# Kernel optimization log

Measured on AMD Instinct MI355X. Metric: run time of the kernel, lower is better.

Reference implementation:

```python
"""Hybrid autoregressive decoder trunk: DEPTH layers, each
  x -> x + 1/2 * postnorm(SwiGLU(prenorm(x)))      macaron half-step FFN 1
    -> x + postnorm(HybridMixer(prenorm(x)))       parallel head groups (Hymba style)
    -> x + 1/2 * postnorm(SwiGLU(prenorm(x)))      macaron half-step FFN 2
HybridMixer: one combined input projection whose columns are partitioned among
  A) S5 complex-diagonal state-space groups (32 groups x 16 channels, 64 complex states per group,
     ZOH discretisation, associative scan over positions), Re(C s) + D u, then GELU + sigmoid GLU,
  B) gated DeltaNet heads (6 x 128) with short causal depthwise conv on q/k/v, per-head decay,
     chunked WY form, gated RMSNorm output,
  C) causal dilated sliding-window attention heads (6 x 128); every head evaluates the branches
     (window, dilation) = (128,1), (512,4), (2048,16) on keys gathered by stride; branch outputs are
     merged per position by their softmax denominators; a T5 relative-position bias table shared by
     all layers is added to the logits,
then per-group output normalisation, concatenation over head groups, one output projection.
Inputs: x (BATCH, SEQ, D_MODEL) float32 plus layer-stacked parameters (leading DEPTH axis) and
the shared relative-bias table (N_BUCKETS, ATTN_HEADS).
Output: (BATCH, SEQ, D_MODEL).
"""
import math
import jax
import jax.numpy as jnp
from jax import lax

D_MODEL = 2048
BATCH = 2
SEQ = 4096
DEPTH = 4

SSM_GROUPS = 32
SSM_CH = 16
SSM_STATE = 64
SSM_WIDTH = SSM_GROUPS * SSM_CH
SSM_DT_MIN = 1e-3
SSM_DT_MAX = 1e-1
DN_HEADS = 6
DN_HEAD_DIM = 128
DN_WIDTH = DN_HEADS * DN_HEAD_DIM
DN_CONV = 4
DN_CHUNK = 64
ATTN_HEADS = 6
ATTN_HEAD_DIM = 128
ATTN_WIDTH = ATTN_HEADS * ATTN_HEAD_DIM
DILATED_PAIRS = ((128, 1), (512, 4), (2048, 16))
ATTN_BLOCK = 128
N_BUCKETS = 32
REL_MAX_DIST = 2048
D_MIX = SSM_WIDTH + DN_WIDTH + ATTN_WIDTH
IN_SPLITS = (SSM_WIDTH, ATTN_WIDTH, ATTN_WIDTH, ATTN_WIDTH, 3 * DN_WIDTH, DN_WIDTH, DN_HEADS, DN_HEADS)
N_IN_COLS = SSM_WIDTH + 3 * ATTN_WIDTH + 4 * DN_WIDTH + 2 * DN_HEADS
D_FF = 5632
NORM_EPS = 1e-6
NEG_INF = -1e30


def rms_norm(x, gain):
    xf = x.astype(jnp.float32)
    y = xf * lax.rsqrt(jnp.mean(xf * xf, axis=-1, keepdims=True) + NORM_EPS)
    return (y * gain.astype(jnp.float32)).astype(x.dtype)


def l2_normalize(x):
    return x * lax.rsqrt(jnp.sum(x * x, axis=-1, keepdims=True) + NORM_EPS)


def swiglu(h, w_gate, w_up, w_down):
    return (jax.nn.silu(h @ w_gate) * (h @ w_up)) @ w_down


def causal_depthwise_conv(x, w):
    k_width, channels = w.shape
    return lax.conv_general_dilated(x, w[:, None, :], window_strides=(1,), padding=((k_width - 1, 0),),
                                    dimension_numbers=('NWC', 'WIO', 'NWC'), feature_group_count=channels)


def s5_layer(u, lam_re, lam_im, b_re, b_im, c_re, c_im, d_skip, log_dt, glu_w, glu_b):
    bsz, seq, _ = u.shape
    f32 = jnp.float32
    uf = u.astype(f32).reshape(bsz, seq, SSM_GROUPS, SSM_CH)
    lam = lax.complex(lam_re.astype(f32), lam_im.astype(f32))
    dt = jnp.exp(log_dt.astype(f32))[:, None]
    lam_bar = jnp.exp(lam * dt)
    b = lax.complex(b_re.astype(f32), b_im.astype(f32))
    b_bar = ((lam_bar - 1.0) / lam)[..., None] * b
    c = lax.complex(c_re.astype(f32), c_im.astype(f32))
    bu = jnp.einsum('gpc,bsgc->bsgp', b_bar, uf.astype(jnp.complex64))
    a = jnp.broadcast_to(lam_bar, bu.shape)

    def combine(e1, e2):
        a1, b1 = e1
        a2, b2 = e2
        return a1 * a2, a2 * b1 + b2

    _, states = lax.associative_scan(combine, (a, bu), axis=1)
    y = jnp.einsum('gcp,bsgp->bsgc', c, states).real + d_skip.astype(f32).reshape(SSM_GROUPS, SSM_CH) * uf
    y = jax.nn.gelu(y.reshape(bsz, seq, SSM_WIDTH))
    return y * jax.nn.sigmoid(y @ glu_w.astype(f32) + glu_b.astype(f32))


def to_chunks(t, chunk):
    bsz, seq, heads = t.shape[:3]
    t = t.reshape(bsz, seq // chunk, chunk, heads, *t.shape[3:])
    return jnp.moveaxis(t, 3, 1)


def gated_delta_rule(q, k, v, g, beta):
    bsz, seq, heads, dk = q.shape
    dv = v.shape[-1]
    q = to_chunks(q * dk ** -0.5, DN_CHUNK)
    k, v = to_chunks(k, DN_CHUNK), to_chunks(v, DN_CHUNK)
    g, beta = to_chunks(g, DN_CHUNK), to_chunks(beta, DN_CHUNK)
    gc = jnp.cumsum(g, axis=-1)
    idx = jnp.arange(DN_CHUNK)
    causal = idx[:, None] >= idx[None, :]
    strict = idx[:, None] > idx[None, :]
    decay = jnp.exp(jnp.where(causal, gc[..., :, None] - gc[..., None, :], NEG_INF))
    k_beta = k * beta[..., None]
    a_mat = jnp.where(strict, jnp.einsum('bhnck,bhnek->bhnce', k_beta, k) * decay, 0.0)
    eye = jnp.eye(DN_CHUNK, dtype=jnp.float32)
    t_inv = lax.linalg.triangular_solve(eye + a_mat, jnp.broadcast_to(eye, a_mat.shape),
                                        left_side=True, lower=True, unit_diagonal=True)
    u = jnp.einsum('bhnce,bhnev->bhncv', t_inv, v * beta[..., None])
    w = jnp.einsum('bhnce,bhnek->bhnck', t_inv, k_beta * jnp.exp(gc)[..., None])
    attn = jnp.einsum('bhnck,bhnek->bhnce', q, k) * decay
    q_dec = q * jnp.exp(gc)[..., None]
    k_tail = k * jnp.exp(gc[..., -1:] - gc)[..., None]
    chunk_decay = jnp.exp(gc[..., -1])
    xs = tuple(jnp.moveaxis(t, 2, 0) for t in (q_dec, k_tail, u, w, attn, chunk_decay))

    def step(state, inp):
        qd, kt, un, wn, an, dec = inp
        v_new = un - jnp.einsum('bhck,bhkv->bhcv', wn, state)
        o = jnp.einsum('bhck,bhkv->bhcv', qd, state) + jnp.einsum('bhce,bhev->bhcv', an, v_new)
        state = state * dec[..., None, None] + jnp.einsum('bhck,bhcv->bhkv', kt, v_new)
        return state, o

    state0 = jnp.zeros((bsz, heads, dk, dv), jnp.float32)
    _, o = lax.scan(step, state0, xs)
    o = jnp.moveaxis(o, 0, 2).reshape(bsz, heads, seq, dv)
    return jnp.swapaxes(o, 1, 2)


def t5_bucket(dist):
    max_exact = N_BUCKETS // 2
    d = jnp.maximum(dist, 1).astype(jnp.float32)
    large = max_exact + jnp.log(d / max_exact) / math.log(REL_MAX_DIST / max_exact) * (N_BUCKETS - max_exact)
    large = jnp.minimum(large.astype(jnp.int32), N_BUCKETS - 1)
    return jnp.where(dist < max_exact, dist, large)


def dilated_branch(q, k, v, rel_bias, window, dil):
    bsz, seq, heads, dh = q.shape
    blk = ATTN_BLOCK
    sub_len = seq // dil
    n_blocks = -(-sub_len // blk)
    sub_pad = n_blocks * blk

    def to_sub(t):
        t = t.astype(jnp.float32).reshape(bsz, sub_len, dil, heads, dh).transpose(0, 2, 1, 3, 4)
        return jnp.pad(t, ((0, 0), (0, 0), (0, sub_pad - sub_len), (0, 0), (0, 0)))

    def band(t):
        tp = jnp.pad(t, ((0, 0), (0, 0), (blk, 0), (0, 0), (0, 0)))
        prev = tp[:, :, :sub_pad].reshape(bsz, dil, n_blocks, blk, heads, dh)
        cur = tp[:, :, blk:].reshape(bsz, dil, n_blocks, blk, heads, dh)
        return jnp.concatenate([prev, cur], axis=3)

    qb = to_sub(q).reshape(bsz, dil, n_blocks, blk, heads, dh) * dh ** -0.5
    kb = band(to_sub(k))
    vb = band(to_sub(v))
    rel = blk + jnp.arange(blk)[:, None] - jnp.arange(2 * blk)[None, :]
    key_idx = jnp.arange(n_blocks)[:, None] * blk + jnp.arange(2 * blk)[None, :] - blk
    valid = ((rel >= 0) & (rel <= window // dil))[None] & (key_idx >= 0)[:, None, :]
    bias = jnp.moveaxis(rel_bias.astype(jnp.float32)[t5_bucket(jnp.maximum(rel, 0) * dil)], -1, 0)
    logits = jnp.einsum('bgnqhd,bgnkhd->bhgnqk', qb, kb) + bias[None, :, None, None]
    logits = jnp.where(valid[None, None, None], logits, NEG_INF)
    m = jnp.max(logits, axis=-1, keepdims=True)
    p = jnp.exp(logits - m)
    s = jnp.sum(p, axis=-1, keepdims=True)
    o = jnp.einsum('bhgnqk,bgnkhd->bgnqhd', p / s, vb)
    lse = (m + jnp.log(s))[..., 0].reshape(bsz, heads, dil, sub_pad)[..., :sub_len]
    o = o.reshape(bsz, dil, sub_pad, heads, dh)[:, :, :sub_len].transpose(0, 2, 1, 3, 4).reshape(bsz, seq, heads, dh)
    lse = lse.transpose(0, 3, 2, 1).reshape(bsz, seq, heads)
    return o, lse


def dilated_attention(q, k, v, rel_bias):
    outs, lses = [], []
    for window, dil in DILATED_PAIRS:
        o, lse = dilated_branch(q, k, v, rel_bias, window, dil)
        outs.append(o)
        lses.append(lse)
    weights = jax.nn.softmax(jnp.stack(lses, axis=0), axis=0)
    return jnp.einsum('gbsh,gbshd->bshd', weights, jnp.stack(outs, axis=0))


def hybrid_mixer(h, w_in, w_out, ssm_lambda_re, ssm_lambda_im, ssm_b_re, ssm_b_im, ssm_c_re, ssm_c_im,
                 ssm_d, ssm_log_dt, ssm_glu_w, ssm_glu_b, ssm_out_gain, dn_conv_w, dn_a_log, dn_dt_bias,
                 dn_norm_gain, attn_out_gain, rel_bias):
    bsz, seq, _ = h.shape
    f32 = jnp.float32
    proj = h @ w_in
    cuts = [sum(IN_SPLITS[:i + 1]) for i in range(len(IN_SPLITS) - 1)]
    u_ssm, a_q, a_k, a_v, dn_qkv, dn_z, dn_a, dn_b = jnp.split(proj, cuts, axis=-1)

    y_ssm = rms_norm(s5_layer(u_ssm, ssm_lambda_re, ssm_lambda_im, ssm_b_re, ssm_b_im, ssm_c_re, ssm_c_im,
                              ssm_d, ssm_log_dt, ssm_glu_w, ssm_glu_b), ssm_out_gain)

    qkv = jax.nn.silu(causal_depthwise_conv(dn_qkv, dn_conv_w)).astype(f32)
    d_q, d_k, d_v = [t.reshape(bsz, seq, DN_HEADS, DN_HEAD_DIM) for t in jnp.split(qkv, 3, axis=-1)]
    d_q, d_k = l2_normalize(d_q), l2_normalize(d_k)
    beta = jax.nn.sigmoid(dn_b.astype(f32))
    g = -jnp.exp(dn_a_log.astype(f32)) * jax.nn.softplus(dn_a.astype(f32) + dn_dt_bias.astype(f32))
    o_dn = gated_delta_rule(d_q, d_k, d_v, g, beta)
    o_dn = rms_norm(o_dn, dn_norm_gain) * jax.nn.silu(dn_z.astype(f32).reshape(bsz, seq, DN_HEADS, DN_HEAD_DIM))
    y_dn = o_dn.reshape(bsz, seq, DN_WIDTH)

    at_q, at_k, at_v = [t.reshape(bsz, seq, ATTN_HEADS, ATTN_HEAD_DIM) for t in (a_q, a_k, a_v)]
    o_at = dilated_attention(at_q, at_k, at_v, rel_bias).reshape(bsz, seq, ATTN_WIDTH)
    y_at = rms_norm(o_at, attn_out_gain)

    mix = jnp.concatenate([y_ssm.astype(h.dtype), y_dn.astype(h.dtype), y_at.astype(h.dtype)], axis=-1)
    return mix @ w_out


def setup_inputs(seed: int = 0) -> dict:
    key = jax.random.key(seed)
    ks = jax.random.split(key, 24)
    f32 = jnp.float32

    def nrm(k, shape, scale):
        return scale * jax.random.normal(k, shape, f32)

    x = jax.random.normal(ks[0], (BATCH, SEQ, D_MODEL), f32)
    norm_gains = 1.0 + nrm(ks[1], (DEPTH, 6, D_MODEL), 0.05)
    ffn_w_gate = nrm(ks[2], (DEPTH, 2, D_MODEL, D_FF), D_MODEL ** -0.5)
    ffn_w_up = nrm(ks[3], (DEPTH, 2, D_MODEL, D_FF), D_MODEL ** -0.5)
    ffn_w_down = nrm(ks[4], (DEPTH, 2, D_FF, D_MODEL), D_FF ** -0.5)
    w_in = nrm(ks[5], (DEPTH, D_MODEL, N_IN_COLS), D_MODEL ** -0.5)
    w_out = nrm(ks[6], (DEPTH, D_MIX, D_MODEL), D_MIX ** -0.5)
    n_idx = jnp.arange(SSM_STATE, dtype=f32)
    ssm_lambda_re = -0.5 + nrm(ks[7], (DEPTH, SSM_GROUPS, SSM_STATE), 0.01)
    ssm_lambda_im = math.pi * n_idx + nrm(ks[8], (DEPTH, SSM_GROUPS, SSM_STATE), 0.01)
    ssm_b_re = nrm(ks[9], (DEPTH, SSM_GROUPS, SSM_STATE, SSM_CH), (2 * SSM_CH) ** -0.5)
    ssm_b_im = nrm(ks[10], (DEPTH, SSM_GROUPS, SSM_STATE, SSM_CH), (2 * SSM_CH) ** -0.5)
    ssm_c_re = nrm(ks[11], (DEPTH, SSM_GROUPS, SSM_CH, SSM_STATE), (2 * SSM_STATE) ** -0.5)
    ssm_c_im = nrm(ks[12], (DEPTH, SSM_GROUPS, SSM_CH, SSM_STATE), (2 * SSM_STATE) ** -0.5)
    ssm_d = nrm(ks[13], (DEPTH, SSM_WIDTH), 1.0)
    ssm_log_dt = jax.random.uniform(ks[14], (DEPTH, SSM_GROUPS), f32, math.log(SSM_DT_MIN), math.log(SSM_DT_MAX))
    ssm_glu_w = nrm(ks[15], (DEPTH, SSM_WIDTH, SSM_WIDTH), SSM_WIDTH ** -0.5)
    ssm_glu_b = nrm(ks[16], (DEPTH, SSM_WIDTH), 0.02)
    ssm_out_gain = 1.0 + nrm(ks[17], (DEPTH, SSM_WIDTH), 0.05)
    dn_conv_w = nrm(ks[18], (DEPTH, DN_CONV, 3 * DN_WIDTH), DN_CONV ** -0.5)
    dn_a_log = jnp.log(jax.random.uniform(ks[19], (DEPTH, DN_HEADS), f32, 1.0, 16.0))
    dt = jnp.exp(jax.random.uniform(ks[20], (DEPTH, DN_HEADS), f32, math.log(1e-3), math.log(1e-1)))
    dn_dt_bias = dt + jnp.log(-jnp.expm1(-dt))
    dn_norm_gain = 1.0 + nrm(ks[21], (DEPTH, DN_HEAD_DIM), 0.05)
    attn_out_gain = 1.0 + nrm(ks[22], (DEPTH, ATTN_WIDTH), 0.05)
    rel_bias = nrm(ks[23], (N_BUCKETS, ATTN_HEADS), 0.5)
    return {'x': x, 'norm_gains': norm_gains, 'ffn_w_gate': ffn_w_gate, 'ffn_w_up': ffn_w_up,
            'ffn_w_down': ffn_w_down, 'w_in': w_in, 'w_out': w_out,
            'ssm_lambda_re': ssm_lambda_re, 'ssm_lambda_im': ssm_lambda_im,
            'ssm_b_re': ssm_b_re, 'ssm_b_im': ssm_b_im, 'ssm_c_re': ssm_c_re, 'ssm_c_im': ssm_c_im,
            'ssm_d': ssm_d, 'ssm_log_dt': ssm_log_dt, 'ssm_glu_w': ssm_glu_w, 'ssm_glu_b': ssm_glu_b,
            'ssm_out_gain': ssm_out_gain, 'dn_conv_w': dn_conv_w, 'dn_a_log': dn_a_log,
            'dn_dt_bias': dn_dt_bias, 'dn_norm_gain': dn_norm_gain, 'attn_out_gain': attn_out_gain,
            'rel_bias': rel_bias}


def reference(x, norm_gains, ffn_w_gate, ffn_w_up, ffn_w_down, w_in, w_out,
              ssm_lambda_re, ssm_lambda_im, ssm_b_re, ssm_b_im, ssm_c_re, ssm_c_im,
              ssm_d, ssm_log_dt, ssm_glu_w, ssm_glu_b, ssm_out_gain, dn_conv_w, dn_a_log,
              dn_dt_bias, dn_norm_gain, attn_out_gain, rel_bias):
    for l in range(DEPTH):
        gains = norm_gains[l]
        h = rms_norm(x, gains[0])
        x = x + 0.5 * rms_norm(swiglu(h, ffn_w_gate[l, 0], ffn_w_up[l, 0], ffn_w_down[l, 0]), gains[1])
        h = rms_norm(x, gains[2])
        mix = hybrid_mixer(h, w_in[l], w_out[l], ssm_lambda_re[l], ssm_lambda_im[l], ssm_b_re[l], ssm_b_im[l],
                           ssm_c_re[l], ssm_c_im[l], ssm_d[l], ssm_log_dt[l], ssm_glu_w[l], ssm_glu_b[l],
                           ssm_out_gain[l], dn_conv_w[l], dn_a_log[l], dn_dt_bias[l], dn_norm_gain[l],
                           attn_out_gain[l], rel_bias)
        x = x + rms_norm(mix, gains[3])
        h = rms_norm(x, gains[4])
        x = x + 0.5 * rms_norm(swiglu(h, ffn_w_gate[l, 1], ffn_w_up[l, 1], ffn_w_down[l, 1]), gains[5])
    return x
```

## Files before the change

### kernel.hip

```cpp
#include <hip/hip_runtime.h>
#include <cstdio>
#include <cstdint>
namespace pg8 {
#define PG8_LAS __attribute__((address_space(3)))
typedef unsigned short bf16_t;
typedef short bf16x8 __attribute__((ext_vector_type(8)));
typedef float f32x4 __attribute__((ext_vector_type(4)));
typedef unsigned u32x4 __attribute__((ext_vector_type(4)));
constexpr int BM = 256, BK = 64, HALF = 128, HTB = HALF * BK * 2  , STAGE_BYTES = 8 * HTB, NXCD = 8, WGM = 8;

__host__ __device__ __forceinline__ int lds_byte(int r, int c) { const int st = (r >> 4) * 2 + (c >> 5), rr = r & 15, cc = c & 31, ob = rr * 64 + cc * 2; return st * 1024 + (ob ^ (((ob >> 9) & 1) << 5)); }
__host__ __device__ __forceinline__ void stage_rc(int b, int& R, int& C) { const int st = b / 1024, sb = b % 1024, swz = sb ^ (((sb >> 9) & 1) << 5); R = (st >> 1) * 16 + swz / 64; C = (st & 1) * 32 + (swz % 64) / 2; }
__host__ __device__ __forceinline__ int perm32(int rho) { const int n = rho >> 4, i = rho & 15; return 8 * (i >> 2) + 4 * n + (i & 3); }

struct Unit { int pm, pn; };
struct Gemm { const bf16_t* A; const bf16_t* Bt; int M, N, K; };

struct StaticOrder {
    int nM, nN, nwg, G, c;
    __host__ __device__ void init(int M, int N, int G_, int c_) { nM = M / BM; nN = N / BM; nwg = nM * nN; G = G_; c = c_; }
    __host__ __device__ bool next(int i, Unit& u) const {
        const long L = (long)i * G + c; if (L >= nwg) return false;
        int wgid = (int)L; { const int q = nwg / NXCD, r = nwg % NXCD, xcd = wgid % NXCD, off = wgid / NXCD; wgid = (xcd < r ? xcd * (q + 1) : r * (q + 1) + (xcd - r) * q) + off; }
        const int nig = WGM * nN, gid = wgid / nig, fm = gid * WGM, gsz = (nM - fm) < WGM ? (nM - fm) : WGM;
        u.pm = fm + ((wgid % nig) % gsz); u.pn = (wgid % nig) / gsz; return true;
    }
    __device__ __forceinline__ void a_ready(const Unit&) const {}
    __device__ __forceinline__ void done(const Unit&) const {}
};

typedef float f32x2c __attribute__((ext_vector_type(2))); typedef __bf16 bf16x2c __attribute__((ext_vector_type(2)));
__device__ __forceinline__ unsigned cvt_pk_bf16(float lo, float hi) { const f32x2c v = {lo, hi}; return __builtin_bit_cast(unsigned, __builtin_convertvector(v, bf16x2c)); }
struct EpiF32 {
    static constexpr bool PERM = false, AFTER_DRAIN = false;
    float* C; int ldc;
    __device__ __forceinline__ void operator()(const f32x4 (&acc)[2][2][4][2], const Unit& u, int wr, int wc, int fr, int fq) const {
        const int row0 = u.pm * BM + wr * 64 + fr, col0 = u.pn * BM + wc * 32 + 4 * fq;
#pragma unroll
        for (int ai = 0; ai < 2; ++ai)
#pragma unroll
            for (int m = 0; m < 4; ++m) { float* rowp = C + (size_t)(row0 + ai * HALF + m * 16) * ldc + col0;
#pragma unroll
                for (int bj = 0; bj < 2; ++bj)
#pragma unroll
                    for (int n = 0; n < 2; ++n) *(f32x4*)(rowp + bj * HALF + n * 16) = acc[ai][bj][m][n]; }
    }
};
struct EpiBf16P {
    static constexpr bool PERM = true, AFTER_DRAIN = false;
    bf16_t* O; int ldc;
    __device__ __forceinline__ void operator()(const f32x4 (&acc)[2][2][4][2], const Unit& u, int wr, int wc, int fr, int fq) const {
        const int row0 = u.pm * BM + wr * 64 + fr, col0 = u.pn * BM + wc * 32 + 8 * fq;
#pragma unroll
        for (int ai = 0; ai < 2; ++ai)
#pragma unroll
            for (int m = 0; m < 4; ++m) { bf16_t* rowp = O + (size_t)(row0 + ai * HALF + m * 16) * ldc + col0;
#pragma unroll
                for (int bj = 0; bj < 2; ++bj) { const f32x4 v0 = acc[ai][bj][m][0], v1 = acc[ai][bj][m][1];
                    u32x4 w; w.x = cvt_pk_bf16(v0[0], v0[1]); w.y = cvt_pk_bf16(v0[2], v0[3]); w.z = cvt_pk_bf16(v1[0], v1[1]); w.w = cvt_pk_bf16(v1[2], v1[3]);
                    *(u32x4*)(rowp + bj * HALF) = w; } }
    }
};
struct EpiSwiGLU {
    static constexpr bool PERM = true, AFTER_DRAIN = false;
    bf16_t* O; int ldc;
    __device__ __forceinline__ static float silu_mul(float g, float u) { return g * u * __builtin_amdgcn_rcpf(1.0f + __builtin_amdgcn_exp2f(-1.44269504089f * g)); }
    __device__ __forceinline__ void operator()(const f32x4 (&acc)[2][2][4][2], const Unit& u, int wr, int wc, int fr, int fq) const {
        const int row0 = u.pm * BM + wr * 64 + fr, col0 = u.pn * HALF + wc * 32 + 8 * fq;
#pragma unroll
        for (int ai = 0; ai < 2; ++ai)
#pragma unroll
            for (int m = 0; m < 4; ++m) { bf16_t* rowp = O + (size_t)(row0 + ai * HALF + m * 16) * ldc + col0;
                const f32x4 g0 = acc[ai][0][m][0], g1 = acc[ai][0][m][1], u0 = acc[ai][1][m][0], u1 = acc[ai][1][m][1];
                u32x4 w; w.x = cvt_pk_bf16(silu_mul(g0[0], u0[0]), silu_mul(g0[1], u0[1])); w.y = cvt_pk_bf16(silu_mul(g0[2], u0[2]), silu_mul(g0[3], u0[3]));
                w.z = cvt_pk_bf16(silu_mul(g1[0], u1[0]), silu_mul(g1[1], u1[1])); w.w = cvt_pk_bf16(silu_mul(g1[2], u1[2]), silu_mul(g1[3], u1[3]));
                *(u32x4*)rowp = w; }
    }
};

template <class Epi, class Sched, bool ALIGN_EPI = false, bool SP2 = false>
__device__ __forceinline__ void gemm_phase(PG8_LAS unsigned char* lds, const Gemm g, const Sched& S, const Epi& E, int tid_in) {
    const int tid = tid_in, wid = __builtin_amdgcn_readfirstlane(tid >> 6), lane = tid & 63, wr = wid >> 2, wc = wid & 3, fr = lane & 15, fq = lane >> 4;
    const int K = g.K, nt = K / BK;
    unsigned voffA[2], voffB[2];
#pragma unroll
    for (int i = 0; i < 2; ++i) { int R, C; stage_rc(tid * 16 + i * 8192, R, C); const int Rb = Epi::PERM ? ((R & ~31) + perm32(R & 31)) : R;
        voffA[i] = (unsigned)(R * K + C) * 2u; voffB[i] = (unsigned)(Rb * K + C) * 2u; }
    const size_t kstep = (size_t)(BK * 2);
    const size_t hstep = (size_t)HALF * K * 2;
    const size_t tstep = 2 * hstep;
    const unsigned ldsw = (unsigned)wid * 1024u;
    const int aoff = lds_byte(wr * 64 + fr, fq * 8), boff = lds_byte(wc * 32 + fr, fq * 8);
#define PG8_SA(b, h) (((b) * 2 + (h)) * HTB)
#define PG8_SB(b, h) ((4 + (b) * 2 + (h)) * HTB)
#define PG8_STAGE(bufoff, gbase, voff) do { _Pragma("unroll") for (int _i = 0; _i < 2; ++_i) \
        __builtin_amdgcn_global_load_lds((const unsigned*)((const char*)(gbase) + (voff)[_i]), (PG8_LAS unsigned*)(lds + (bufoff) + ldsw + _i * 8192), 16, 0, 0); } while (0)
#define PG8_LDA(dst, b, h) do { _Pragma("unroll") for (int m = 0; m < 4; ++m) _Pragma("unroll") for (int k = 0; k < 2; ++k) dst[m][k] = *(const PG8_LAS bf16x8*)(lds + PG8_SA(b, h) + aoff + m * 2048 + k * 1024); } while (0)
#define PG8_LDB(dst, b, h) do { _Pragma("unroll") for (int n = 0; n < 2; ++n) _Pragma("unroll") for (int k = 0; k < 2; ++k) dst[n][k] = *(const PG8_LAS bf16x8*)(lds + PG8_SB(b, h) + boff + n * 2048 + k * 1024); } while (0)
#define PG8_MMA(ai, bj, At, Bt) do { __builtin_amdgcn_s_setprio(1); _Pragma("unroll") for (int m = 0; m < 4; ++m) _Pragma("unroll") for (int n = 0; n < 2; ++n) _Pragma("unroll") for (int k = 0; k < 2; ++k) \
        acc[ai][bj][m][n] = __builtin_amdgcn_mfma_f32_16x16x32_bf16(Bt[n][k], At[m][k], acc[ai][bj][m][n], 0, 0, 0); __builtin_amdgcn_s_setprio(0); } while (0)
#define PG8_WAIT_V(n) asm volatile("s_waitcnt vmcnt(" #n ")" ::: "memory")
#define PG8_WAIT_L(n) asm volatile("s_waitcnt lgkmcnt(" #n ")" ::: "memory")
#define PG8_BAR __builtin_amdgcn_s_barrier()
#define PG8_SCHED __builtin_amdgcn_sched_barrier(0)
    Unit cur, nxt; int ui = 0;
    if (!S.next(0, cur)) return;
    f32x4 acc[2][2][4][2];
#pragma unroll
    for (int a = 0; a < 2; ++a)
#pragma unroll
        for (int b = 0; b < 2; ++b)
#pragma unroll
            for (int m = 0; m < 4; ++m)
#pragma unroll
                for (int n = 0; n < 2; ++n) acc[a][b][m][n] = (f32x4){0.f, 0.f, 0.f, 0.f};
    bf16x8 At[4][2], B0[2][2], B1[2][2];
    const char* cA = (const char*)g.A + (size_t)cur.pm * tstep; const char* cB = (const char*)g.Bt + (size_t)cur.pn * tstep;
    S.a_ready(cur);
    if constexpr (SP2) {
        PG8_STAGE(PG8_SB(0, 0), cB, voffB); PG8_STAGE(PG8_SB(0, 1), cB + hstep, voffB); PG8_STAGE(PG8_SA(0, 0), cA, voffA); PG8_STAGE(PG8_SA(0, 1), cA + hstep, voffA);
        if (wr == 1) PG8_BAR;
        PG8_WAIT_V(2); PG8_BAR;
        PG8_STAGE(PG8_SB(1, 0), cB + kstep, voffB); PG8_STAGE(PG8_SA(1, 0), cA + kstep, voffA); PG8_STAGE(PG8_SB(1, 1), cB + hstep + kstep, voffB);
        PG8_WAIT_V(6); PG8_BAR;
    } else {
        PG8_STAGE(PG8_SB(0, 0), cB, voffB); PG8_STAGE(PG8_SA(0, 0), cA, voffA); PG8_STAGE(PG8_SB(0, 1), cB + hstep, voffB); PG8_STAGE(PG8_SA(0, 1), cA + hstep, voffA);
        if (wr == 1) PG8_BAR;
        PG8_WAIT_V(4); PG8_BAR;
        PG8_STAGE(PG8_SB(1, 0), cB + kstep, voffB); PG8_STAGE(PG8_SA(1, 0), cA + kstep, voffA); PG8_STAGE(PG8_SB(1, 1), cB + hstep + kstep, voffB);
        PG8_WAIT_V(6); PG8_BAR;
    }
    for (;;) {
        const bool has_next = S.next(ui + 1, nxt);
        const char* nA = has_next ? (const char*)g.A + (size_t)nxt.pm * tstep : cA; const char* nB = has_next ? (const char*)g.Bt + (size_t)nxt.pn * tstep : cB;
        for (int t = 0; t < nt; t += 2) {
            const bool last = (t == nt - 2);
            const char* a1 = cA + (size_t)(t + 1) * kstep;
            const char* a2 = last ? nA : cA + (size_t)(t + 2) * kstep; const char* b2 = last ? nB : cB + (size_t)(t + 2) * kstep;
            const char* a3 = a2 + kstep; const char* b3 = b2 + kstep;
            if (last && has_next) S.a_ready(nxt);
            if constexpr (SP2) {
            PG8_LDB(B0, 0, 0); PG8_LDB(B1, 0, 1); PG8_SCHED; PG8_LDA(At, 0, 0); PG8_STAGE(PG8_SA(1, 1), a1 + hstep, voffA);
            PG8_WAIT_V(8); PG8_WAIT_L(0); PG8_BAR; PG8_MMA(0, 0, At, B0); PG8_MMA(0, 1, At, B1); PG8_BAR; PG8_SCHED;
            PG8_LDA(At, 0, 1); PG8_STAGE(PG8_SB(0, 0), b2, voffB); PG8_STAGE(PG8_SB(0, 1), b2 + hstep, voffB); PG8_STAGE(PG8_SA(0, 0), a2, voffA);
            PG8_WAIT_V(8); PG8_WAIT_L(0); PG8_BAR; PG8_MMA(1, 0, At, B0); PG8_MMA(1, 1, At, B1); PG8_BAR; PG8_SCHED;
            PG8_LDB(B0, 1, 0); PG8_LDB(B1, 1, 1); PG8_SCHED; PG8_LDA(At, 1, 0); PG8_STAGE(PG8_SA(0, 1), a2 + hstep, voffA);
            PG8_WAIT_V(8); PG8_WAIT_L(0); PG8_BAR; PG8_MMA(0, 0, At, B0); PG8_MMA(0, 1, At, B1); PG8_BAR; PG8_SCHED;
            PG8_LDA(At, 1, 1); PG8_STAGE(PG8_SB(1, 0), b3, voffB); PG8_STAGE(PG8_SB(1, 1), b3 + hstep, voffB); PG8_STAGE(PG8_SA(1, 0), a3, voffA);
            PG8_WAIT_V(8); PG8_WAIT_L(0); PG8_BAR; PG8_MMA(1, 0, At, B0); PG8_MMA(1, 1, At, B1); PG8_BAR; PG8_SCHED;
            } else {
            PG8_LDB(B0, 0, 0); PG8_SCHED; PG8_LDA(At, 0, 0); PG8_STAGE(PG8_SA(1, 1), a1 + hstep, voffA);
            PG8_WAIT_L(8); PG8_BAR; PG8_WAIT_L(0); PG8_MMA(0, 0, At, B0); PG8_BAR; PG8_SCHED;
            PG8_LDB(B1, 0, 1); PG8_STAGE(PG8_SB(0, 0), b2, voffB);
            PG8_BAR; PG8_WAIT_L(0); PG8_MMA(0, 1, At, B1); PG8_BAR;
            PG8_LDA(At, 0, 1); PG8_STAGE(PG8_SA(0, 0), a2, voffA);
            PG8_BAR; PG8_WAIT_L(0); PG8_MMA(1, 0, At, B0); PG8_BAR; PG8_SCHED;
            PG8_STAGE(PG8_SB(0, 1), b2 + hstep, voffB);
            PG8_WAIT_V(6); PG8_BAR; PG8_MMA(1, 1, At, B1); PG8_BAR;
            PG8_LDB(B0, 1, 0); PG8_SCHED; PG8_LDA(At, 1, 0); PG8_STAGE(PG8_SA(0, 1), a2 + hstep, voffA);
            PG8_WAIT_L(8); PG8_BAR; PG8_WAIT_L(0); PG8_MMA(0, 0, At, B0); PG8_BAR; PG8_SCHED;
            PG8_LDB(B1, 1, 1); PG8_STAGE(PG8_SB(1, 0), b3, voffB);
            PG8_BAR; PG8_WAIT_L(0); PG8_MMA(0, 1, At, B1); PG8_BAR;
            PG8_LDA(At, 1, 1); PG8_STAGE(PG8_SA(1, 0), a3, voffA);
            PG8_BAR; PG8_WAIT_L(0); PG8_MMA(1, 0, At, B0); PG8_BAR; PG8_SCHED;
            PG8_STAGE(PG8_SB(1, 1), b3 + hstep, voffB);
            PG8_WAIT_V(6); PG8_BAR; PG8_MMA(1, 1, At, B1); PG8_BAR;
            }
        }
        if constexpr (ALIGN_EPI) { if (wr == 0) PG8_BAR; }
        if constexpr (!Epi::AFTER_DRAIN) { E(acc, cur, wr, wc, fr, fq); S.done(cur); }
        if (!has_next) break;
#pragma unroll
        for (int a = 0; a < 2; ++a)
#pragma unroll
            for (int b = 0; b < 2; ++b)
#pragma unroll
                for (int m = 0; m < 4; ++m)
#pragma unroll
                    for (int n = 0; n < 2; ++n) acc[a][b][m][n] = (f32x4){0.f, 0.f, 0.f, 0.f};
        cur = nxt; cA = nA; cB = nB; ++ui;
        if constexpr (ALIGN_EPI) { if (wr == 1) PG8_BAR; }
    }
    PG8_WAIT_V(0);
    if constexpr (!ALIGN_EPI) { if (wr == 0) PG8_BAR; }
    PG8_BAR;
    if constexpr (Epi::AFTER_DRAIN) { E.fused(acc, cur, wr, wc, fr, fq, lds, wid, lane); S.done(cur); }
#undef PG8_SA
#undef PG8_SB
#undef PG8_STAGE
#undef PG8_LDA
#undef PG8_LDB
#undef PG8_MMA
#undef PG8_WAIT_V
#undef PG8_WAIT_L
#undef PG8_BAR
#undef PG8_SCHED
}
}

#define LAS __attribute__((address_space(3)))
typedef unsigned short bf16_t;
typedef float f32x4 __attribute__((ext_vector_type(4)));
typedef float f32x2 __attribute__((ext_vector_type(2)));
typedef unsigned u32x4 __attribute__((ext_vector_type(4)));
typedef unsigned u32x2 __attribute__((ext_vector_type(2)));
constexpr int NWAVES = 8, NTHR = 512;
constexpr int D = 2048, SEQ = 4096, M = 8192, DEPTH = 4, DFF = 5632, NGU = 2 * DFF, NIN = 5900, NINP = 6144;
constexpr int PC_SSM = 0, PC_AQ = 512, PC_AK = 1280, PC_AV = 2048, PC_DQKV = 2816, PC_DZ = 5120, PC_DA = 5888, PC_DB = 5894;
constexpr float EPS = 1e-6f;
enum { I_X = 0, I_GAINS, I_WG, I_WU, I_WD, I_WIN, I_WOUT, I_LRE, I_LIM, I_BRE, I_BIM, I_CRE, I_CIM, I_SD, I_LOGDT, I_GLUW, I_GLUB, I_SGAIN, I_CONVW, I_ALOG, I_DTB, I_DNG, I_ATG, I_RELB, N_IN };
constexpr size_t MiB = 1ull << 20;
constexpr size_t WS_CTL = 0, CTL_ZERO_BYTES = 1 * MiB;
constexpr size_t WS_WGU = 1 * MiB;
constexpr size_t WS_WD = WS_WGU + 352 * MiB;
constexpr size_t WS_WIN = WS_WD + 176 * MiB;
constexpr size_t WS_WOUT = WS_WIN + 96 * MiB;
constexpr size_t WS_WGLU = WS_WOUT + 32 * MiB;
constexpr size_t WS_X = WS_WGLU + 2 * MiB;
constexpr size_t WS_H = WS_X + 64 * MiB;
constexpr size_t WS_ACT = WS_H + 32 * MiB;
constexpr size_t WS_Y = WS_ACT + 88 * MiB;
constexpr size_t WS_PROJ = WS_Y + 64 * MiB;
constexpr size_t WS_MIX = WS_PROJ + 192 * MiB;
constexpr size_t WS_SSME = WS_MIX + 32 * MiB;
constexpr size_t WS_YG = WS_SSME + 2 * MiB;
constexpr size_t WS_YGB = WS_YG + 16 * MiB;
constexpr size_t WS_Z = WS_YGB + 8 * MiB;
constexpr size_t WS_DQ = WS_Z + 16 * MiB;
constexpr size_t WS_DK = WS_DQ + 24 * MiB;
constexpr size_t WS_DV = WS_DK + 24 * MiB;
constexpr size_t WS_DO = WS_DV + 24 * MiB;
constexpr size_t WS_DBG = WS_DO + 24 * MiB;
constexpr size_t WS_DWN = WS_DQ;
constexpr size_t WS_DQD = WS_DWN + 12 * MiB;
constexpr size_t WS_DKT = WS_DQD + 12 * MiB;
constexpr size_t WS_DAT = WS_DKT + 12 * MiB;
constexpr size_t WS_DUD = WS_DAT + 6 * MiB;
constexpr size_t WS_DCD = WS_DUD + 24 * MiB;
static_assert(WS_DCD + 1 * MiB <= WS_DO, "DN overlay");
constexpr size_t WS_AO = WS_DBG + 1 * MiB;
constexpr size_t WS_ALSE = WS_AO + 72 * MiB;
constexpr size_t WS_DSS = WS_ALSE + 1 * MiB;
constexpr size_t WS_DVN = WS_DSS + 24 * MiB;
constexpr size_t WS_END = WS_DVN + 12 * MiB;
constexpr int CW_BAR = 4096;
constexpr int LDS_BYTES = 155648, MISC_OFF = LDS_BYTES - 256;

#define XB_TMO      128
#define XB_XCNT(j)  (256  + 64 * (j))
#define XB_XSUB(j)  (1280 + 64 * (j))
#define XB_XGEN(j)  (2304 + 64 * (j))
#define XB_TOP      3328
#define XB_TOPGEN   3392
#define XCD_BAR_WORDS 3456
#define XB_SPIN_CAP (1u << 18)

__device__ __forceinline__ unsigned xb_ld(unsigned* p)              { return __hip_atomic_load(p, __ATOMIC_RELAXED, __HIP_MEMORY_SCOPE_AGENT); }
__device__ __forceinline__ unsigned xb_add(unsigned* p, unsigned v) { return __hip_atomic_fetch_add(p, v, __ATOMIC_RELAXED, __HIP_MEMORY_SCOPE_AGENT); }
__device__ __forceinline__ unsigned xb_xcc_id() { return (unsigned)__builtin_amdgcn_s_getreg((3 << 11) | 20) & 0xFu; }
#define XB_SPIN(cond, bar) do { unsigned _sp = 0; while (cond) { __builtin_amdgcn_s_sleep(1); \
    if ((++_sp & 255u) == 0u) { if (xb_ld(&(bar)[XB_TMO])) break; if (_sp > XB_SPIN_CAP) { atomicAdd(&(bar)[XB_TMO], 1u); break; } } } } while (0)

struct XcdBarrier {
    unsigned* bar; unsigned x;
    volatile LAS unsigned* st;
};

__device__ __forceinline__ XcdBarrier xcd_barrier_post(unsigned* bar, volatile LAS unsigned* st) {
    XcdBarrier b; b.bar = bar; b.x = xb_xcc_id(); b.st = st;
    if (threadIdx.x == 0) (void)xb_add(&bar[XB_XCNT(b.x)], 1u);
    return b;
}
__device__ __forceinline__ void xcd_barrier_complete(unsigned* bar, unsigned x, unsigned& nloc, unsigned& nx) {
    const unsigned G = gridDim.x * gridDim.y * gridDim.z;
    unsigned sum, cnt, mine, sp = 0u;
    for (;;) {
        sum = 0u; cnt = 0u; mine = 0u;
#pragma unroll
        for (unsigned j = 0; j < 16; ++j) { const unsigned c = xb_ld(&bar[XB_XCNT(j)]); sum += c; cnt += (c > 0u) ? 1u : 0u; mine = (j == x) ? c : mine; }
        if (sum == G) break;
        __builtin_amdgcn_s_sleep(1);
        if ((++sp & 255u) == 0u) { if (xb_ld(&bar[XB_TMO])) break; if (sp > XB_SPIN_CAP) { atomicAdd(&bar[XB_TMO], 1u); break; } }
    }
    nloc = mine > 0u ? mine : 1u; nx = cnt > 0u ? cnt : 1u;
}

__device__ __forceinline__ void xcd_barrier(const XcdBarrier& b) {
    asm volatile("s_waitcnt vmcnt(0)" ::: "memory");
    __syncthreads();
    if (threadIdx.x == 0) {
        unsigned bz_ = 0; asm volatile("" : "+s"(bz_)); unsigned* bar = b.bar + bz_;
        __builtin_amdgcn_s_waitcnt(0);
        unsigned nloc = b.st[0], nx = b.st[1];
        if (nloc == 0u) { xcd_barrier_complete(bar, b.x, nloc, nx); b.st[0] = nloc; b.st[1] = nx; }
        const unsigned old = xb_add(&bar[XB_XSUB(b.x)], 1u);
        const unsigned gen = old / nloc;
        if (old + 1u == (gen + 1u) * nloc) {
            __builtin_amdgcn_fence(__ATOMIC_RELEASE, "agent");
            asm volatile("s_waitcnt vmcnt(0)" ::: "memory");
            const unsigned og = xb_add(&bar[XB_TOP], 1u);
            const unsigned tg = og / nx;
            if (og + 1u == (tg + 1u) * nx) xb_add(&bar[XB_TOPGEN], 1u);
            else XB_SPIN(xb_ld(&bar[XB_TOPGEN]) == tg, bar);
            __builtin_amdgcn_fence(__ATOMIC_ACQUIRE, "agent");
            xb_add(&bar[XB_XGEN(b.x)], 1u);
            asm volatile("s_waitcnt vmcnt(0)" ::: "memory");
        } else {
            XB_SPIN(xb_ld(&bar[XB_XGEN(b.x)]) == gen, bar);
            __builtin_amdgcn_fence(__ATOMIC_ACQUIRE, "agent");
            asm volatile("s_waitcnt vmcnt(0)" ::: "memory");
        }
    }
    __syncthreads();
}

struct Args { const float* in[24]; float* out; unsigned char* ws; int ph_lo, ph_hi; };
__device__ __forceinline__ float shx(int lane, float v, int o) { return __int_as_float(__builtin_amdgcn_ds_bpermute((lane ^ o) << 2, __float_as_int(v))); }
__device__ __forceinline__ float wave_sum(int lane, float v) {
#pragma unroll
    for (int o = 1; o < 64; o <<= 1) v += shx(lane, v, o);
    return v;
}
__device__ __forceinline__ float wave_max(int lane, float v) {
#pragma unroll
    for (int o = 1; o < 64; o <<= 1) v = fmaxf(v, shx(lane, v, o));
    return v;
}
__device__ __forceinline__ unsigned pk2(float lo, float hi) { return pg8::cvt_pk_bf16(lo, hi); }
__device__ __forceinline__ float bf_lo(unsigned w) { return __uint_as_float(w << 16); }
__device__ __forceinline__ float bf_hi(unsigned w) { return __uint_as_float(w & 0xffff0000u); }
__device__ __forceinline__ float sigmoidf_(float x) { return 1.0f / (1.0f + expf(-x)); }
__device__ __forceinline__ float siluf_(float x) { return x / (1.0f + expf(-x)); }
#define LDS_WAIT() asm volatile("s_waitcnt lgkmcnt(0)" ::: "memory")

__device__ __forceinline__ void transpose_item(const float* W, int ldw, int k0, int ns0, int nvalid, bf16_t* WT, int K, int nd0, LAS float* scr, int lane, bool vec4) {
    if (vec4) { const int c4 = lane & 7, kr = lane >> 3;
#pragma unroll
        for (int i = 0; i < 8; ++i) { const int kk = 8 * i + kr; const f32x4 v = *(const f32x4*)(W + (size_t)(k0 + kk) * ldw + ns0 + 4 * c4);
            scr[kk * 33 + 4 * c4] = v.x; scr[kk * 33 + 4 * c4 + 1] = v.y; scr[kk * 33 + 4 * c4 + 2] = v.z; scr[kk * 33 + 4 * c4 + 3] = v.w; } }
    else { const int c = lane & 31;
#pragma unroll 8
        for (int i = 0; i < 32; ++i) { const int kk = 2 * i + (lane >> 5); scr[kk * 33 + c] = (c < nvalid) ? W[(size_t)(k0 + kk) * ldw + ns0 + c] : 0.f; } }
    LDS_WAIT(); asm volatile("" ::: "memory");
    const int c8 = lane & 7;
#pragma unroll
    for (int j = 0; j < 4; ++j) { const int n = (lane >> 3) + 8 * j; const LAS float* s = scr + (8 * c8) * 33 + n;
        u32x4 o; o.x = pk2(s[0 * 33], s[1 * 33]); o.y = pk2(s[2 * 33], s[3 * 33]); o.z = pk2(s[4 * 33], s[5 * 33]); o.w = pk2(s[6 * 33], s[7 * 33]);
        *(u32x4*)(WT + (size_t)(nd0 + n) * K + k0 + 8 * c8) = o; }
    LDS_WAIT(); asm volatile("" ::: "memory");
}
__device__ __forceinline__ void rmsnorm_row_bf16(const float* xrow, const float* gain, bf16_t* orow, int lane) {
    f32x4 v[8]; float ss = 0.f;
#pragma unroll
    for (int j = 0; j < 8; ++j) { v[j] = ((const f32x4*)xrow)[lane + 64 * j]; ss += (v[j].x * v[j].x + v[j].y * v[j].y) + (v[j].z * v[j].z + v[j].w * v[j].w); }
    const float r = rsqrtf(wave_sum(lane, ss) * (1.f / D) + EPS);
#pragma unroll
    for (int j = 0; j < 8; ++j) { const f32x4 g = ((const f32x4*)gain)[lane + 64 * j]; u32x2 w; w.x = pk2(v[j].x * r * g.x, v[j].y * r * g.y); w.y = pk2(v[j].z * r * g.z, v[j].w * r * g.w);
        ((u32x2*)orow)[lane + 64 * j] = w; }
}
constexpr int CV_GU = 2 * 352 * 32, CV_D = 2 * 64 * 88, CV_IN = 192 * 32, CV_OUT = 64 * 32, CV_GLU = 16 * 8, CV_ITEMS = CV_GU + CV_D + CV_IN + CV_OUT + CV_GLU;
__device__ __forceinline__ void convert_item(const Args& a, unsigned char* ws, int L, int it, LAS float* scr, int lane) {
    int r = it;
    if (r < CV_GU) { const int mi = L * 2 + r / (352 * 32), q = r % (352 * 32), kb = q / 352, ng = q % 352, nd0 = 32 * ng, pn = nd0 >> 8, wi = nd0 & 255, bj = wi >> 7, i = wi & 127;
        const float* W = (bj ? a.in[I_WU] : a.in[I_WG]) + (size_t)mi * D * DFF;
        transpose_item(W, DFF, 64 * kb, 128 * pn + i, 32, (bf16_t*)(ws + WS_WGU) + (size_t)mi * NGU * D, D, nd0, scr, lane, true); return; }
    r -= CV_GU;
    if (r < CV_D) { const int mi = L * 2 + r / (64 * 88), q = r % (64 * 88), kb = q / 64, ng = q % 64;
        transpose_item(a.in[I_WD] + (size_t)mi * DFF * D, D, 64 * kb, 32 * ng, 32, (bf16_t*)(ws + WS_WD) + (size_t)mi * D * DFF, DFF, 32 * ng, scr, lane, true); return; }
    r -= CV_D;
    if (r < CV_IN) { const int kb = r / 192, ng = r % 192; int nv = NIN - 32 * ng; nv = nv > 32 ? 32 : (nv < 0 ? 0 : nv);
        transpose_item(a.in[I_WIN] + (size_t)L * D * NIN, NIN, 64 * kb, 32 * ng, nv, (bf16_t*)(ws + WS_WIN) + (size_t)L * NINP * D, D, 32 * ng, scr, lane, nv == 32); return; }
    r -= CV_IN;
    if (r < CV_OUT) { const int kb = r / 64, ng = r % 64;
        transpose_item(a.in[I_WOUT] + (size_t)L * D * D, D, 64 * kb, 32 * ng, 32, (bf16_t*)(ws + WS_WOUT) + (size_t)L * D * D, D, 32 * ng, scr, lane, true); return; }
    r -= CV_OUT;
    { const int kb = r / 16, ng = r % 16;
        transpose_item(a.in[I_GLUW] + (size_t)L * 512 * 512, 512, 64 * kb, 32 * ng, 32, (bf16_t*)(ws + WS_WGLU) + (size_t)L * 512 * 512, 512, 32 * ng, scr, lane, true); }
}
__device__ __forceinline__ void p0_prologue(const Args& a, unsigned char* ws, LAS unsigned char* lds, int blk, int G, int tid) {
    const int lane = tid & 63, wave = __builtin_amdgcn_readfirstlane(tid >> 6), gw = blk * NWAVES + wave, ngw = G * NWAVES;
    LAS float* scr = (LAS float*)(lds + wave * 16384);
    for (int it = gw; it < CV_ITEMS; it += ngw) convert_item(a, ws, 0, it, scr, lane);
    for (int m = gw; m < M; m += ngw) rmsnorm_row_bf16(a.in[I_X] + (size_t)m * D, a.in[I_GAINS], (bf16_t*)(ws + WS_H) + (size_t)m * D, lane);
}
constexpr int CW_Q = 8192, CW_DONE = 8192 + 64 * 8;
__device__ __forceinline__ void conv_slot(const Args& a, unsigned char* ws, int L, int slot, unsigned target, LAS unsigned char* lds, volatile LAS unsigned* MISC, int tid) {
    if (L >= DEPTH) return;
    const int lane = tid & 63, wave = __builtin_amdgcn_readfirstlane(tid >> 6);
    unsigned* q = (unsigned*)(ws + WS_CTL) + CW_Q + 64 * L; unsigned* dn = (unsigned*)(ws + WS_CTL) + CW_DONE + 64 * slot;
    LAS float* scr = (LAS float*)(lds + wave * 16384);
    __syncthreads();
    if (target && tid == 0) __hip_atomic_fetch_add(dn, 1u, __ATOMIC_RELAXED, __HIP_MEMORY_SCOPE_AGENT);
    for (;;) {
        if (tid == 0) { unsigned base = 0xffffffffu;
            if (!target || __hip_atomic_load(dn, __ATOMIC_RELAXED, __HIP_MEMORY_SCOPE_AGENT) < target) base = __hip_atomic_fetch_add(q, 8u, __ATOMIC_RELAXED, __HIP_MEMORY_SCOPE_AGENT);
            MISC[16] = base; }
        __syncthreads();
        const unsigned base = MISC[16];
        __syncthreads();
        if (base >= (unsigned)CV_ITEMS) break;
        const int it = (int)base + wave;
        if (it < CV_ITEMS) convert_item(a, ws, L, it, scr, lane);
    }
}

__device__ __forceinline__ void bf8_to_f32(const u32x4 w, float (&o)[8]) { o[0] = bf_lo(w.x); o[1] = bf_hi(w.x); o[2] = bf_lo(w.y); o[3] = bf_hi(w.y); o[4] = bf_lo(w.z); o[5] = bf_hi(w.z); o[6] = bf_lo(w.w); o[7] = bf_hi(w.w); }
template <bool SRC_F32, bool DST_F32>
__device__ __forceinline__ void thin_phase(const void* xsrc, void* xdst, const bf16_t* y, const float* gpost, float scale, const float* gpre, bf16_t* h, int blk, int G, int tid) {
    const int lane = tid & 63, wave = __builtin_amdgcn_readfirstlane(tid >> 6), gw = blk * NWAVES + wave, ngw = G * NWAVES;
    for (int m = gw; m < M; m += ngw) {
        float yv[4][8], xv[4][8]; float ss = 0.f;
#pragma unroll
        for (int j = 0; j < 4; ++j) { bf8_to_f32(((const u32x4*)(y + (size_t)m * D))[lane + 64 * j], yv[j]);
            if (SRC_F32) { const f32x4 a0 = ((const f32x4*)((const float*)xsrc + (size_t)m * D))[(lane + 64 * j) * 2], a1 = ((const f32x4*)((const float*)xsrc + (size_t)m * D))[(lane + 64 * j) * 2 + 1];
                xv[j][0] = a0.x; xv[j][1] = a0.y; xv[j][2] = a0.z; xv[j][3] = a0.w; xv[j][4] = a1.x; xv[j][5] = a1.y; xv[j][6] = a1.z; xv[j][7] = a1.w; }
            else bf8_to_f32(((const u32x4*)((const bf16_t*)xsrc + (size_t)m * D))[lane + 64 * j], xv[j]);
#pragma unroll
            for (int i = 0; i < 8; ++i) ss += yv[j][i] * yv[j][i]; }
        const float r1 = rsqrtf(wave_sum(lane, ss) * (1.f / D) + EPS) * scale; float s2 = 0.f;
#pragma unroll
        for (int j = 0; j < 4; ++j) { const f32x4 g0 = ((const f32x4*)gpost)[(lane + 64 * j) * 2], g1 = ((const f32x4*)gpost)[(lane + 64 * j) * 2 + 1]; const float gg[8] = {g0.x, g0.y, g0.z, g0.w, g1.x, g1.y, g1.z, g1.w};
#pragma unroll
            for (int i = 0; i < 8; ++i) { xv[j][i] += yv[j][i] * r1 * gg[i]; s2 += xv[j][i] * xv[j][i]; }
            if (DST_F32) { ((f32x4*)((float*)xdst + (size_t)m * D))[(lane + 64 * j) * 2] = (f32x4){xv[j][0], xv[j][1], xv[j][2], xv[j][3]}; ((f32x4*)((float*)xdst + (size_t)m * D))[(lane + 64 * j) * 2 + 1] = (f32x4){xv[j][4], xv[j][5], xv[j][6], xv[j][7]}; }
            else { u32x4 w; w.x = pk2(xv[j][0], xv[j][1]); w.y = pk2(xv[j][2], xv[j][3]); w.z = pk2(xv[j][4], xv[j][5]); w.w = pk2(xv[j][6], xv[j][7]); ((u32x4*)((bf16_t*)xdst + (size_t)m * D))[lane + 64 * j] = w; } }
        if (h) { const float r2 = rsqrtf(wave_sum(lane, s2) * (1.f / D) + EPS);
#pragma unroll
            for (int j = 0; j < 4; ++j) { const f32x4 g0 = ((const f32x4*)gpre)[(lane + 64 * j) * 2], g1 = ((const f32x4*)gpre)[(lane + 64 * j) * 2 + 1];
                u32x4 w; w.x = pk2(xv[j][0] * r2 * g0.x, xv[j][1] * r2 * g0.y); w.y = pk2(xv[j][2] * r2 * g0.z, xv[j][3] * r2 * g0.w); w.z = pk2(xv[j][4] * r2 * g1.x, xv[j][5] * r2 * g1.y); w.w = pk2(xv[j][6] * r2 * g1.z, xv[j][7] * r2 * g1.w);
                ((u32x4*)(h + (size_t)m * D))[lane + 64 * j] = w; } }
    }
}

__device__ __forceinline__ void ssm_lambda(const Args& a, int l, int g, int p, float& ar, float& ai, float& cr, float& ci) {
    const float lr = a.in[I_LRE][(l * 32 + g) * 64 + p], li = a.in[I_LIM][(l * 32 + g) * 64 + p], dt = expf(a.in[I_LOGDT][l * 32 + g]);
    const float x = lr * dt, yy = li * dt; float sn, cs; sincosf(yy, &sn, &cs); const float mag = expf(x);
    ar = mag * cs; ai = mag * sn;
    const float sh = sinf(0.5f * yy); const float er = expm1f(x) * cs - 2.f * sh * sh, ei = ai;
    const float den = 1.f / (lr * lr + li * li); cr = (er * lr + ei * li) * den; ci = (ei * lr - er * li) * den;
}
__device__ __forceinline__ void ssm_local(const Args& a, unsigned char* ws, int l, int blk, int G, int tid, LAS unsigned char* lds) {
    const int lane = tid & 63, wave = __builtin_amdgcn_readfirstlane(tid >> 6), gw = blk * NWAVES + wave, ngw = G * NWAVES;
    const bf16_t* proj = (const bf16_t*)(ws + WS_PROJ); f32x2* E = (f32x2*)(ws + WS_SSME);
    LAS f32x4* ubuf = (LAS f32x4*)(lds + wave * 4096);
    for (int wu = gw; wu < 4096; wu += ngw) {
        const int b = wu >> 11, g = (wu >> 6) & 31, ch = wu & 63;
        const bf16_t* up = proj + (size_t)(b * SEQ + ch * 64) * NINP + PC_SSM + g * 16;
        const u32x4 ub0 = *(const u32x4*)(up + (size_t)lane * NINP), ub1 = *(const u32x4*)(up + (size_t)lane * NINP + 8);
        float ar, ai, cr, ci; ssm_lambda(a, l, g, lane, ar, ai, cr, ci);
        float bbr[16], bbi[16];
        { const f32x4* br = (const f32x4*)(a.in[I_BRE] + ((size_t)(l * 32 + g) * 64 + lane) * 16); const f32x4* bi = (const f32x4*)(a.in[I_BIM] + ((size_t)(l * 32 + g) * 64 + lane) * 16);
#pragma unroll
          for (int q = 0; q < 4; ++q) { const f32x4 x = br[q], y = bi[q];
#pragma unroll
              for (int e = 0; e < 4; ++e) { bbr[4 * q + e] = cr * x[e] - ci * y[e]; bbi[4 * q + e] = cr * y[e] + ci * x[e]; } } }
        { float t0[8], t1[8]; bf8_to_f32(ub0, t0); bf8_to_f32(ub1, t1);
          ubuf[lane * 4 + 0] = (f32x4){t0[0], t0[1], t0[2], t0[3]}; ubuf[lane * 4 + 1] = (f32x4){t0[4], t0[5], t0[6], t0[7]}; ubuf[lane * 4 + 2] = (f32x4){t1[0], t1[1], t1[2], t1[3]}; ubuf[lane * 4 + 3] = (f32x4){t1[4], t1[5], t1[6], t1[7]}; }
        LDS_WAIT(); asm volatile("" ::: "memory");
        float sr = 0.f, si = 0.f;
#pragma unroll 4
        for (int t = 0; t < 64; ++t) { float bur = 0.f, bui = 0.f;
#pragma unroll
            for (int q = 0; q < 4; ++q) { const f32x4 u = ubuf[t * 4 + q];
#pragma unroll
                for (int e = 0; e < 4; ++e) { bur += bbr[4 * q + e] * u[e]; bui += bbi[4 * q + e] * u[e]; } }
            const float nr = ar * sr - ai * si + bur, ni = ar * si + ai * sr + bui; sr = nr; si = ni;
        }
        E[(size_t)wu * 64 + lane] = (f32x2){sr, si};
        LDS_WAIT(); asm volatile("" ::: "memory");
    }
}
__device__ __forceinline__ float gelu_tanh(float y) { return 0.5f * y * (1.0f + tanhf(0.7978845608028654f * (y + 0.044715f * y * y * y))); }
constexpr int SSM_WLDS = 4096 + 8 * 65 * 8 + 16 * 65 * 8;
__device__ __forceinline__ void ssm_final_unit(const Args& a, unsigned char* ws, int l, int wu, LAS unsigned char* wlds, int lane) {
    const bf16_t* proj = (const bf16_t*)(ws + WS_PROJ); const f32x2* E = (const f32x2*)(ws + WS_SSME);
    float* YG = (float*)(ws + WS_YG); bf16_t* YGB = (bf16_t*)(ws + WS_YGB);
    LAS f32x4* ubuf = (LAS f32x4*)wlds; LAS f32x2* sbuf = (LAS f32x2*)(wlds + 4096); LAS f32x2* cbuf = sbuf + 8 * 65;
    const int b = wu >> 11, g = (wu >> 6) & 31, ch = wu & 63;
    const size_t row0 = (size_t)b * SEQ + ch * 64;
    const bf16_t* up = proj + row0 * NINP + PC_SSM + g * 16;
    const u32x4 ub0 = *(const u32x4*)(up + (size_t)lane * NINP), ub1 = *(const u32x4*)(up + (size_t)lane * NINP + 8);
    float ar, ai, cr, ci; ssm_lambda(a, l, g, lane, ar, ai, cr, ci);
    float bbr[16], bbi[16];
    { const f32x4* br = (const f32x4*)(a.in[I_BRE] + ((size_t)(l * 32 + g) * 64 + lane) * 16); const f32x4* bi = (const f32x4*)(a.in[I_BIM] + ((size_t)(l * 32 + g) * 64 + lane) * 16);
#pragma unroll
      for (int q = 0; q < 4; ++q) { const f32x4 x = br[q], y = bi[q];
#pragma unroll
          for (int e = 0; e < 4; ++e) { bbr[4 * q + e] = cr * x[e] - ci * y[e]; bbi[4 * q + e] = cr * y[e] + ci * x[e]; } } }
#pragma unroll
    for (int c = 0; c < 16; ++c) cbuf[c * 65 + lane] = (f32x2){a.in[I_CRE][((size_t)(l * 32 + g) * 16 + c) * 64 + lane], a.in[I_CIM][((size_t)(l * 32 + g) * 16 + c) * 64 + lane]};
    { float t0[8], t1[8]; bf8_to_f32(ub0, t0); bf8_to_f32(ub1, t1);
      ubuf[lane * 4 + 0] = (f32x4){t0[0], t0[1], t0[2], t0[3]}; ubuf[lane * 4 + 1] = (f32x4){t0[4], t0[5], t0[6], t0[7]}; ubuf[lane * 4 + 2] = (f32x4){t1[0], t1[1], t1[2], t1[3]}; ubuf[lane * 4 + 3] = (f32x4){t1[4], t1[5], t1[6], t1[7]}; }
    float pr = ar, pi = ai;
#pragma unroll
    for (int q = 0; q < 6; ++q) { const float nr = pr * pr - pi * pi, ni = 2.f * pr * pi; pr = nr; pi = ni; }
    float sr = 0.f, si = 0.f;
    { const f32x2* e = E + (size_t)(wu - ch) * 64 + lane;
#pragma unroll 4
      for (int m2 = 0; m2 < ch; ++m2) { const f32x2 ev = e[(size_t)m2 * 64]; const float nr = pr * sr - pi * si + ev.x, ni = pr * si + pi * sr + ev.y; sr = nr; si = ni; } }
    const int c = lane & 15, tq = lane >> 4;
    const float dsk = a.in[I_SD][l * 512 + g * 16 + c];
    LDS_WAIT(); asm volatile("" ::: "memory");
    for (int tg = 0; tg < 8; ++tg) {
#pragma unroll
        for (int tt = 0; tt < 8; ++tt) { float bur = 0.f, bui = 0.f;
#pragma unroll
            for (int q = 0; q < 4; ++q) { const f32x4 u = ubuf[(tg * 8 + tt) * 4 + q];
#pragma unroll
                for (int e = 0; e < 4; ++e) { bur += bbr[4 * q + e] * u[e]; bui += bbi[4 * q + e] * u[e]; } }
            const float nr = ar * sr - ai * si + bur, ni = ar * si + ai * sr + bui; sr = nr; si = ni;
            sbuf[tt * 65 + lane] = (f32x2){sr, si};
        }
        LDS_WAIT(); asm volatile("" ::: "memory");
        float y0 = 0.f, y1 = 0.f;
#pragma unroll 8
        for (int p = 0; p < 64; ++p) { const f32x2 cc = cbuf[c * 65 + p]; const f32x2 s0 = sbuf[tq * 65 + p], s1 = sbuf[(tq + 4) * 65 + p];
            y0 += cc.x * s0.x - cc.y * s0.y; y1 += cc.x * s1.x - cc.y * s1.y; }
        LDS_WAIT(); asm volatile("" ::: "memory");
        const float yy[2] = {y0, y1};
#pragma unroll
        for (int j = 0; j < 2; ++j) { const int t = tg * 8 + tq + 4 * j; const float u = ((LAS float*)ubuf)[t * 16 + c]; const float v = gelu_tanh(yy[j] + dsk * u);
            YG[(row0 + t) * 512 + g * 16 + c] = v; YGB[(row0 + t) * 512 + g * 16 + c] = (bf16_t)(pk2(v, 0.f) & 0xffffu); }
    }
    LDS_WAIT(); asm volatile("" ::: "memory");
}

__device__ __forceinline__ void mix_phase(const Args& a, unsigned char* ws, int l, int blk, int G, int tid) {
    const int lane = tid & 63, wave = __builtin_amdgcn_readfirstlane(tid >> 6), gw = blk * NWAVES + wave, ngw = G * NWAVES;
    const bf16_t* proj = (const bf16_t*)(ws + WS_PROJ); const float* YG = (const float*)(ws + WS_YG); const float* Z = (const float*)(ws + WS_Z);
    const float* DO = (const float*)(ws + WS_DO); const float* AO = (const float*)(ws + WS_AO); const float* ALSE = (const float*)(ws + WS_ALSE);
    bf16_t* MIX = (bf16_t*)(ws + WS_MIX);
    const float* glub = a.in[I_GLUB] + l * 512; const float* sg = a.in[I_SGAIN] + l * 512; const float* dng = a.in[I_DNG] + l * 128; const float* atg = a.in[I_ATG] + l * 768;
    for (int m = gw; m < M; m += ngw) {
        { float v[8]; float ss = 0.f; const f32x4* yp = (const f32x4*)(YG + (size_t)m * 512 + 8 * lane); const f32x4* zp = (const f32x4*)(Z + (size_t)m * 512 + 8 * lane); const f32x4* bp = (const f32x4*)(glub + 8 * lane);
#pragma unroll
          for (int q = 0; q < 2; ++q) { const f32x4 y = yp[q], z = zp[q], bb = bp[q];
#pragma unroll
              for (int e = 0; e < 4; ++e) { v[4 * q + e] = y[e] * sigmoidf_(z[e] + bb[e]); ss += v[4 * q + e] * v[4 * q + e]; } }
          const float r = rsqrtf(wave_sum(lane, ss) * (1.f / 512.f) + EPS); const f32x4* gp = (const f32x4*)(sg + 8 * lane); const f32x4 g0 = gp[0], g1 = gp[1];
          u32x4 w; w.x = pk2(v[0] * r * g0.x, v[1] * r * g0.y); w.y = pk2(v[2] * r * g0.z, v[3] * r * g0.w); w.z = pk2(v[4] * r * g1.x, v[5] * r * g1.y); w.w = pk2(v[6] * r * g1.z, v[7] * r * g1.w);
          *(u32x4*)(MIX + (size_t)m * D + 8 * lane) = w; }
#pragma unroll
        for (int h = 0; h < 6; ++h) { const f32x2 o = *(const f32x2*)(DO + (size_t)m * 768 + h * 128 + 2 * lane); const unsigned zw = *(const unsigned*)(proj + (size_t)m * NINP + PC_DZ + h * 128 + 2 * lane); const f32x2 z = {bf_lo(zw), bf_hi(zw)};
            const float r = rsqrtf(wave_sum(lane, o.x * o.x + o.y * o.y) * (1.f / 128.f) + EPS); const f32x2 g = *(const f32x2*)(dng + 2 * lane);
            *(unsigned*)(MIX + (size_t)m * D + 512 + h * 128 + 2 * lane) = pk2(o.x * r * g.x * siluf_(z.x), o.y * r * g.y * siluf_(z.y)); }
        { float oa[6][2]; float ss = 0.f;
#pragma unroll
          for (int h = 0; h < 6; ++h) { const float l0 = ALSE[(size_t)m * 8 + h], l1 = ALSE[(size_t)(M + m) * 8 + h], l2 = ALSE[(size_t)(2 * M + m) * 8 + h];
              const float mx = fmaxf(l0, fmaxf(l1, l2)); const float w0 = expf(l0 - mx), w1 = expf(l1 - mx), w2 = expf(l2 - mx), inv = 1.f / (w0 + w1 + w2);
              const f32x2 a0 = *(const f32x2*)(AO + (size_t)m * 768 + h * 128 + 2 * lane), a1 = *(const f32x2*)(AO + (size_t)(M + m) * 768 + h * 128 + 2 * lane), a2 = *(const f32x2*)(AO + (size_t)(2 * M + m) * 768 + h * 128 + 2 * lane);
              oa[h][0] = (w0 * a0.x + w1 * a1.x + w2 * a2.x) * inv; oa[h][1] = (w0 * a0.y + w1 * a1.y + w2 * a2.y) * inv; ss += oa[h][0] * oa[h][0] + oa[h][1] * oa[h][1]; }
          const float r = rsqrtf(wave_sum(lane, ss) * (1.f / 768.f) + EPS);
#pragma unroll
          for (int h = 0; h < 6; ++h) { const f32x2 g = *(const f32x2*)(atg + h * 128 + 2 * lane);
              *(unsigned*)(MIX + (size_t)m * D + 1280 + h * 128 + 2 * lane) = pk2(oa[h][0] * r * g.x, oa[h][1] * r * g.y); } }
    }
}

typedef pg8::StaticOrder GemmOrder;
typedef short bf16x8 __attribute__((ext_vector_type(8)));
__device__ __forceinline__ int kperm(int k) { return (k & ~31) + 8 * ((k & 15) >> 2) + 4 * ((k >> 4) & 1) + (k & 3); }
__device__ __forceinline__ bf16x8 pack8(const f32x4 a, const f32x4 b) { u32x4 w; w.x = pk2(a[0], a[1]); w.y = pk2(a[2], a[3]); w.z = pk2(b[0], b[1]); w.w = pk2(b[2], b[3]); return __builtin_bit_cast(bf16x8, w); }
constexpr int DP_KS = 0, DP_VS = 33024, DP_QS = 66048, DP_KB = 99072, DP_QB = 117504, DP_MISC = 135936, DP_ATL = 137216, DP_AP = 68;
__device__ __forceinline__ void dn_chunk_prep(const Args& a, unsigned char* ws, int l, int unit, LAS unsigned char* lds, int tid) {
    const int lane = tid & 63, wave = __builtin_amdgcn_readfirstlane(tid >> 6), q4 = lane >> 4, fr = lane & 15;
    const bf16_t* proj = (const bf16_t*)(ws + WS_PROJ);
    const int bh = unit >> 6, n = unit & 63, b = bh / 6, h = bh % 6, t0 = n * 64; const size_t row0 = (size_t)b * SEQ + t0;
    LAS float* ks = (LAS float*)(lds + DP_KS); LAS float* vs = (LAS float*)(lds + DP_VS); LAS float* qs = (LAS float*)(lds + DP_QS);
    LAS unsigned char* kb = lds + DP_KB; LAS unsigned char* qb = lds + DP_QB; LAS float* gcs = (LAS float*)(lds + DP_MISC); LAS float* bes = gcs + 64; LAS float* egs = gcs + 128;
    bf16_t* WN = (bf16_t*)(ws + WS_DWN) + (size_t)unit * 8192; bf16_t* QD = (bf16_t*)(ws + WS_DQD) + (size_t)unit * 8192; bf16_t* KT = (bf16_t*)(ws + WS_DKT) + (size_t)unit * 8192;
    bf16_t* AT = (bf16_t*)(ws + WS_DAT) + (size_t)unit * 4096; float* UD = (float*)(ws + WS_DUD) + (size_t)unit * 8192; float* CD = (float*)(ws + WS_DCD);
    const float* cw = a.in[I_CONVW] + (size_t)l * 4 * 2304;
    __syncthreads();
    { const int d = tid & 127, c0 = 16 * (tid >> 7); float xin[3][19], wv[3][4];
#pragma unroll
      for (int w3 = 0; w3 < 3; ++w3) { const int chn = w3 * 768 + h * 128 + d;
#pragma unroll
          for (int i = 0; i < 4; ++i) wv[w3][i] = cw[i * 2304 + chn];
#pragma unroll
          for (int i = 0; i < 19; ++i) xin[w3][i] = (t0 + c0 - 3 + i >= 0) ? __uint_as_float((unsigned)proj[(row0 + c0 - 3 + i) * NINP + PC_DQKV + chn] << 16) : 0.f; }
#pragma unroll
      for (int w3 = 0; w3 < 3; ++w3) { LAS float* dst = w3 == 0 ? qs : (w3 == 1 ? ks : vs);
#pragma unroll
          for (int c = 0; c < 16; ++c) { const float acc = wv[w3][0] * xin[w3][c] + wv[w3][1] * xin[w3][c + 1] + wv[w3][2] * xin[w3][c + 2] + wv[w3][3] * xin[w3][c + 3];
              dst[(c0 + c) * 129 + d] = acc * __builtin_amdgcn_rcpf(1.0f + __builtin_amdgcn_exp2f(-1.44269504089f * acc)); } } }
    if (wave == 0) { const size_t row = row0 + lane; const float av = __uint_as_float((unsigned)proj[row * NINP + PC_DA + h] << 16), bv = __uint_as_float((unsigned)proj[row * NINP + PC_DB + h] << 16);
        const float x = av + a.in[I_DTB][l * 6 + h]; const float sp = fmaxf(x, 0.f) + log1pf(expf(-fabsf(x))); float g = -expf(a.in[I_ALOG][l * 6 + h]) * sp;
#pragma unroll
        for (int o = 1; o < 64; o <<= 1) { const float t = __int_as_float(__builtin_amdgcn_ds_bpermute(((lane - o) & 63) << 2, __float_as_int(g))); if (lane >= o) g += t; }
        gcs[lane] = g; bes[lane] = sigmoidf_(bv); egs[lane] = expf(g); if (lane == 63) CD[unit] = expf(g); }
    __syncthreads();
    { const int c = wave * 8 + (lane >> 3), sg = lane & 7; float qv[16], kv[16]; float sq = 0.f, sk = 0.f;
#pragma unroll
      for (int i = 0; i < 16; ++i) { qv[i] = qs[c * 129 + 16 * sg + i]; kv[i] = ks[c * 129 + 16 * sg + i]; sq += qv[i] * qv[i]; sk += kv[i] * kv[i]; }
#pragma unroll
      for (int o = 1; o < 8; o <<= 1) { sq += shx(lane, sq, o); sk += shx(lane, sk, o); }
      const float qsc = rsqrtf(sq + EPS) * 0.08838834764831845f, ksc = rsqrtf(sk + EPS);
#pragma unroll
      for (int i = 0; i < 16; ++i) { qv[i] *= qsc; kv[i] *= ksc; qs[c * 129 + 16 * sg + i] = qv[i]; ks[c * 129 + 16 * sg + i] = kv[i]; }
      u32x4 w0, w1; w0.x = pk2(qv[0], qv[1]); w0.y = pk2(qv[2], qv[3]); w0.z = pk2(qv[4], qv[5]); w0.w = pk2(qv[6], qv[7]); w1.x = pk2(qv[8], qv[9]); w1.y = pk2(qv[10], qv[11]); w1.z = pk2(qv[12], qv[13]); w1.w = pk2(qv[14], qv[15]);
      *(LAS u32x4*)(qb + c * 288 + sg * 32) = w0; *(LAS u32x4*)(qb + c * 288 + sg * 32 + 16) = w1;
      w0.x = pk2(kv[0], kv[1]); w0.y = pk2(kv[2], kv[3]); w0.z = pk2(kv[4], kv[5]); w0.w = pk2(kv[6], kv[7]); w1.x = pk2(kv[8], kv[9]); w1.y = pk2(kv[10], kv[11]); w1.z = pk2(kv[12], kv[13]); w1.w = pk2(kv[14], kv[15]);
      *(LAS u32x4*)(kb + c * 288 + sg * 32) = w0; *(LAS u32x4*)(kb + c * 288 + sg * 32 + 16) = w1; }
    __syncthreads();
    { const float gl = gcs[63];
      for (int it = 0; it < 16; ++it) { const int idx = it * NTHR + tid, c = idx >> 7, d = idx & 127;
          const int p = d, blk32 = p & ~31, pp = p & 31, qq = pp >> 3, jj = pp & 7, dk = blk32 + ((jj < 4) ? 4 * qq + jj : 16 + 4 * qq + (jj - 4));
          QD[c * 128 + p] = (bf16_t)(pk2(qs[c * 129 + dk] * egs[c], 0.f) & 0xffffu); }
      for (int it = 0; it < 16; ++it) { const int idx = it * NTHR + tid, dk = idx >> 6, p = idx & 63;
          const int blk32 = p & ~31, pp = p & 31, qq = pp >> 3, jj = pp & 7, c = blk32 + ((jj < 4) ? 4 * qq + jj : 16 + 4 * qq + (jj - 4));
          KT[dk * 64 + p] = (bf16_t)(pk2(ks[c * 129 + dk] * expf(gl - gcs[c]), 0.f) & 0xffffu); } }
    __syncthreads();
    LAS float* Am = qs;
    for (int job = wave; job < 32; job += NWAVES) { const int kind = job >> 4, ti = (job >> 2) & 3, tj = job & 3;
        f32x4 acc = {0.f, 0.f, 0.f, 0.f};
        if (ti >= tj) { const LAS unsigned char* ab = (kind ? qb : kb) + (16 * ti + fr) * 288 + q4 * 16; const LAS unsigned char* bb = kb + (16 * tj + fr) * 288 + q4 * 16;
#pragma unroll
            for (int k4 = 0; k4 < 4; ++k4) acc = __builtin_amdgcn_mfma_f32_16x16x32_bf16(*(const LAS bf16x8*)(ab + k4 * 64), *(const LAS bf16x8*)(bb + k4 * 64), acc, 0, 0, 0); }
        const int e = 16 * tj + fr; const float ge = gcs[e];
#pragma unroll
        for (int r = 0; r < 4; ++r) { const int c = 16 * ti + 4 * q4 + r; const float dec = expf(fminf(gcs[c] - ge, 0.f));
            if (kind == 0) { Am[c * DP_AP + e] = (c > e) ? bes[c] * acc[r] * dec : 0.f; }
            else { *(LAS bf16_t*)(lds + DP_ATL + c * 144 + kperm(e) * 2) = (bf16_t)(pk2((c >= e) ? acc[r] * dec : 0.f, 0.f) & 0xffffu); } } }
    __syncthreads();
    { const int c = tid >> 3, pc = tid & 7; *(u32x4*)(AT + c * 64 + pc * 8) = *(const LAS u32x4*)(lds + DP_ATL + c * 144 + pc * 16); }
    if (tid < 256) { const int col = tid & 127; const bool isw = tid >= 128; float x[64]; int zoff = 0; asm volatile("" : "+v"(zoff));
        const LAS float* Amv = Am + zoff;
#pragma unroll
        for (int c = 0; c < 64; ++c) x[c] = isw ? ks[c * 129 + col] * bes[c] * egs[c] : vs[c * 129 + col] * bes[c];
#pragma unroll
        for (int c = 1; c < 64; ++c) { float s0 = x[c], s1 = 0.f, s2 = 0.f, s3 = 0.f;
#pragma unroll
            for (int e4 = 0; e4 < (c + 3) / 4; ++e4) { const f32x4 av = *(const LAS f32x4*)(Amv + c * DP_AP + 4 * e4);
                if (4 * e4 + 0 < c) s0 -= av[0] * x[4 * e4 + 0]; if (4 * e4 + 1 < c) s1 -= av[1] * x[4 * e4 + 1];
                if (4 * e4 + 2 < c) s2 -= av[2] * x[4 * e4 + 2]; if (4 * e4 + 3 < c) s3 -= av[3] * x[4 * e4 + 3]; }
            x[c] = (s0 + s1) + (s2 + s3); }
        if (!isw) { const int s8 = col >> 4, f = col & 15;
#pragma unroll
            for (int mt = 0; mt < 4; ++mt)
#pragma unroll
                for (int qq = 0; qq < 4; ++qq) *(f32x4*)(UD + ((size_t)((s8 * 4 + mt) * 64 + qq * 16 + f)) * 4) = (f32x4){x[16 * mt + 4 * qq], x[16 * mt + 4 * qq + 1], x[16 * mt + 4 * qq + 2], x[16 * mt + 4 * qq + 3]}; }
        else { const int p = kperm(col);
#pragma unroll
            for (int c = 0; c < 64; ++c) *(LAS bf16_t*)(kb + c * 288 + p * 2) = (bf16_t)(pk2(-x[c], 0.f) & 0xffffu); } }
    __syncthreads();
#pragma unroll
    for (int i = 0; i < 2; ++i) { const int pi = tid + NTHR * i, c = pi >> 4, pc = pi & 15; *(u32x4*)(WN + c * 128 + pc * 8) = *(const LAS u32x4*)(kb + c * 288 + pc * 16); }
}
constexpr int DS2_WN = 0, DS2_KT = 18432, DS2_BYTES = 38912;
__device__ __forceinline__ void dn_scan_wg2(unsigned char* ws, int bh, int half, LAS unsigned char* lds, int tid) {
    const int lane = tid & 63, wv = __builtin_amdgcn_readfirstlane(tid >> 6), s8 = half * 4 + (wv & 3), q4 = lane >> 4, fr = lane & 15; const bool cw = wv < 4;
    const f32x4 z4 = {0.f, 0.f, 0.f, 0.f};
    f32x4 S[8]; bf16x8 Sb[4];
#pragma unroll
    for (int i = 0; i < 8; ++i) S[i] = z4;
#pragma unroll
    for (int i = 0; i < 4; ++i) Sb[i] = pack8(z4, z4);
    const int r16a = tid >> 4, pc16 = tid & 15, r8a = tid >> 3, pc8 = tid & 7;
    const unsigned char* gWN = ws + WS_DWN + (size_t)bh * 64 * 16384; const unsigned char* gKT = ws + WS_DKT + (size_t)bh * 64 * 16384;
    const f32x4* gUD = (const f32x4*)(ws + WS_DUD) + ((size_t)bh * 64 * 8 + s8) * 256 + lane;
    bf16x8* gSS = (bf16x8*)(ws + WS_DSS) + ((size_t)bh * 64 * 8 + s8) * 256 + lane; bf16x8* gVN = (bf16x8*)(ws + WS_DVN) + ((size_t)bh * 64 * 8 + s8) * 128 + lane;
    u32x4 st[4]; f32x4 udn[4]; float decn;
    const float* gCD = (const float*)(ws + WS_DCD) + bh * 64;
#define DN_LOAD2(n_) do { const size_t o16 = (size_t)(n_) * 16384; \
        st[0] = *(const u32x4*)(gWN + o16 + r16a * 256 + pc16 * 16); st[1] = *(const u32x4*)(gWN + o16 + (r16a + 32) * 256 + pc16 * 16); \
        st[2] = *(const u32x4*)(gKT + o16 + r8a * 128 + pc8 * 16); st[3] = *(const u32x4*)(gKT + o16 + (r8a + 64) * 128 + pc8 * 16); \
        decn = gCD[n_]; \
        if (cw) { _Pragma("unroll") for (int mt = 0; mt < 4; ++mt) udn[mt] = gUD[(size_t)(n_) * 2048 + mt * 64]; } } while (0)
    DN_LOAD2(0);
    const LAS unsigned char* aW = lds + DS2_WN + fr * 288 + q4 * 16; const LAS unsigned char* aK = lds + DS2_KT + fr * 160 + q4 * 16;
    for (int n = 0; n < 64; ++n) {
        __syncthreads();
        *(LAS u32x4*)(lds + DS2_WN + r16a * 288 + pc16 * 16) = st[0]; *(LAS u32x4*)(lds + DS2_WN + (r16a + 32) * 288 + pc16 * 16) = st[1];
        *(LAS u32x4*)(lds + DS2_KT + r8a * 160 + pc8 * 16) = st[2]; *(LAS u32x4*)(lds + DS2_KT + (r8a + 64) * 160 + pc8 * 16) = st[3];
        f32x4 vn[4];
#pragma unroll
        for (int mt = 0; mt < 4; ++mt) vn[mt] = udn[mt];
        const float dec = decn;
        if (cw) {
#pragma unroll
        for (int i = 0; i < 4; ++i) gSS[(size_t)n * 2048 + i * 64] = Sb[i]; }
        { const int nn = n + 1 < 64 ? n + 1 : 63; DN_LOAD2(nn); }
        __syncthreads();
        if (cw) {
        bf16x8 fw[16], fk[16];
#pragma unroll
        for (int i = 0; i < 16; ++i) fw[i] = *(const LAS bf16x8*)(aW + (i >> 2) * 16 * 288 + (i & 3) * 64);
        __builtin_amdgcn_sched_barrier(0);
#pragma unroll
        for (int k4 = 0; k4 < 4; ++k4)
#pragma unroll
            for (int mt = 0; mt < 4; ++mt) vn[mt] = __builtin_amdgcn_mfma_f32_16x16x32_bf16(fw[mt * 4 + k4], Sb[k4], vn[mt], 0, 0, 0);
        __builtin_amdgcn_sched_barrier(0);
#pragma unroll
        for (int i = 0; i < 16; ++i) fk[i] = *(const LAS bf16x8*)(aK + (i >> 1) * 16 * 160 + (i & 1) * 64);
#pragma unroll
        for (int t8 = 0; t8 < 8; ++t8) S[t8] = S[t8] * dec;
        bf16x8 Vb[2]; Vb[0] = pack8(vn[0], vn[1]); Vb[1] = pack8(vn[2], vn[3]);
        gVN[(size_t)n * 1024] = Vb[0]; gVN[(size_t)n * 1024 + 64] = Vb[1];
        __builtin_amdgcn_sched_barrier(0);
#pragma unroll
        for (int k2 = 0; k2 < 2; ++k2)
#pragma unroll
            for (int t8 = 0; t8 < 8; ++t8) S[t8] = __builtin_amdgcn_mfma_f32_16x16x32_bf16(fk[t8 * 2 + k2], Vb[k2], S[t8], 0, 0, 0);
#pragma unroll
        for (int i = 0; i < 4; ++i) Sb[i] = pack8(S[2 * i], S[2 * i + 1]);
        }
    }
#undef DN_LOAD2
    __syncthreads();
}
__device__ __forceinline__ void dn_out_unit(unsigned char* ws, int unit, int tid) {
    const int lane = tid & 63, s8 = __builtin_amdgcn_readfirstlane(tid >> 6), q4 = lane >> 4, fr = lane & 15;
    const int bh = unit >> 6, n = unit & 63, b = bh / 6, h = bh % 6;
    const bf16_t* qd = (const bf16_t*)(ws + WS_DQD) + (size_t)unit * 8192 + fr * 128 + q4 * 8; const bf16_t* at = (const bf16_t*)(ws + WS_DAT) + (size_t)unit * 4096 + fr * 64 + q4 * 8;
    const bf16x8* gSS = (const bf16x8*)(ws + WS_DSS) + ((size_t)unit * 8 + s8) * 256 + lane; const bf16x8* gVN = (const bf16x8*)(ws + WS_DVN) + ((size_t)unit * 8 + s8) * 128 + lane;
    bf16x8 Sb[4], Vb[2], fq[16], fa[8];
#pragma unroll
    for (int i = 0; i < 4; ++i) Sb[i] = gSS[i * 64];
    Vb[0] = gVN[0]; Vb[1] = gVN[64];
#pragma unroll
    for (int i = 0; i < 16; ++i) fq[i] = *(const bf16x8*)(qd + (i >> 2) * 2048 + (i & 3) * 32);
#pragma unroll
    for (int i = 0; i < 8; ++i) fa[i] = *(const bf16x8*)(at + (i >> 1) * 1024 + (i & 1) * 32);
    __builtin_amdgcn_sched_barrier(0);
    f32x4 o[4]; float* DO = (float*)(ws + WS_DO);
#pragma unroll
    for (int mt = 0; mt < 4; ++mt) o[mt] = (f32x4){0.f, 0.f, 0.f, 0.f};
#pragma unroll
    for (int k4 = 0; k4 < 4; ++k4)
#pragma unroll
        for (int mt = 0; mt < 4; ++mt) o[mt] = __builtin_amdgcn_mfma_f32_16x16x32_bf16(fq[mt * 4 + k4], Sb[k4], o[mt], 0, 0, 0);
#pragma unroll
    for (int k2 = 0; k2 < 2; ++k2)
#pragma unroll
        for (int mt = 0; mt < 4; ++mt) o[mt] = __builtin_amdgcn_mfma_f32_16x16x32_bf16(fa[mt * 2 + k2], Vb[k2], o[mt], 0, 0, 0);
#pragma unroll
    for (int mt = 0; mt < 4; ++mt) { float* orow = DO + ((size_t)b * SEQ + n * 64 + 16 * mt + 4 * q4) * 768 + h * 128 + 16 * s8 + fr;
#pragma unroll
        for (int r = 0; r < 4; ++r) orow[(size_t)r * 768] = o[mt][r]; }
}

typedef short s16x4 __attribute__((ext_vector_type(4)));
constexpr int A2_K = 0, A2_V = 73728, A2_BIAS = 147456, A2_P = 288;
__device__ __forceinline__ s16x4 tr_read(const LAS unsigned char* p) { return __builtin_bit_cast(s16x4, __builtin_amdgcn_ds_read_tr16_b64_v4i16((LAS s16x4*)p)); }
__device__ __forceinline__ void attn_unit_mfma(const Args& a, unsigned char* ws, int unit, LAS unsigned char* lds, int tid) {
    const int lane = tid & 63, w = __builtin_amdgcn_readfirstlane(tid >> 6), q4 = lane >> 4, fr = lane & 15;
    const bf16_t* proj = (const bf16_t*)(ws + WS_PROJ);
    const int gi = unit / 384, rem = unit % 384, b = rem / 192, h = (rem >> 5) % 6, idx = rem & 31;
    const int dl = gi == 0 ? 1 : (gi == 1 ? 4 : 16), r = idx % dl, qb = idx / dl, i0 = qb * 128;
    float* AO = (float*)(ws + WS_AO) + (size_t)gi * M * 768; float* ALSE = (float*)(ws + WS_ALSE) + (size_t)gi * M * 8;
    LAS unsigned char* Kl = lds + A2_K; LAS unsigned char* Vl = lds + A2_V; LAS float* biasT = (LAS float*)(lds + A2_BIAS);
    __syncthreads();
    for (int it = tid; it < 256 * 16; it += NTHR) { const int kk = it >> 4, c8 = it & 15, j = i0 - 128 + kk;
        u32x4 kw = {0u, 0u, 0u, 0u}, vw = {0u, 0u, 0u, 0u};
        if (j >= 0) { const size_t row = (size_t)b * SEQ + (size_t)j * dl + r; kw = *(const u32x4*)(proj + row * NINP + PC_AK + h * 128 + 8 * c8); vw = *(const u32x4*)(proj + row * NINP + PC_AV + h * 128 + 8 * c8); }
        *(LAS u32x4*)(Kl + kk * A2_P + c8 * 16) = kw; *(LAS u32x4*)(Vl + kk * A2_P + c8 * 16) = vw; }
    if (tid < 129) { const int dist = tid * dl; int bucket;
        if (dist < 16) bucket = dist; else { const float lg = 16.f + logf((float)dist / 16.f) / 4.852030263919617f * 16.f; bucket = (int)lg; bucket = bucket > 31 ? 31 : bucket; }
        biasT[tid] = a.in[I_RELB][bucket * 6 + h]; }
    const size_t qrow = (size_t)b * SEQ + (size_t)(i0 + 16 * w + fr) * dl + r;
    bf16x8 Qf[4];
    { const bf16_t* qp = proj + qrow * NINP + PC_AQ + h * 128 + 8 * q4;
#pragma unroll
      for (int ks = 0; ks < 4; ++ks) Qf[ks] = *(const bf16x8*)(qp + 32 * ks); }
    __syncthreads();
    f32x4 sc9[9]; float mx = -1e30f;
#pragma unroll
    for (int t = 0; t < 9; ++t) { f32x4 acc = {0.f, 0.f, 0.f, 0.f}; const LAS unsigned char* kr = Kl + (16 * (w + t) + fr) * A2_P + q4 * 16;
#pragma unroll
        for (int ks = 0; ks < 4; ++ks) acc = __builtin_amdgcn_mfma_f32_16x16x32_bf16(*(const LAS bf16x8*)(kr + ks * 64), Qf[ks], acc, 0, 0, 0);
#pragma unroll
        for (int e = 0; e < 4; ++e) { const int rel = 128 + fr - 16 * t - 4 * q4 - e, kl = 16 * (w + t) + 4 * q4 + e; const bool valid = (rel >= 0) && (rel <= 128) && (i0 - 128 + kl >= 0);
            const float s = valid ? acc[e] * 0.08838834764831845f + biasT[rel < 0 ? 0 : (rel > 128 ? 128 : rel)] : -1e30f; acc[e] = s; mx = fmaxf(mx, s); }
        sc9[t] = acc; }
    mx = fmaxf(mx, shx(lane, mx, 16)); mx = fmaxf(mx, shx(lane, mx, 32));
    float sum = 0.f;
#pragma unroll
    for (int t = 0; t < 9; ++t)
#pragma unroll
        for (int e = 0; e < 4; ++e) { const float p = __expf(sc9[t][e] - mx); sc9[t][e] = p; sum += p; }
    sum += shx(lane, sum, 16); sum += shx(lane, sum, 32);
    f32x4 o[8];
#pragma unroll
    for (int dt = 0; dt < 8; ++dt) o[dt] = (f32x4){0.f, 0.f, 0.f, 0.f};
    const f32x4 z4 = {0.f, 0.f, 0.f, 0.f};
#pragma unroll
    for (int s = 0; s < 5; ++s) { const bf16x8 Pf = pack8(sc9[2 * s], s < 4 ? sc9[2 * s + 1] : z4);
        const LAS unsigned char* v0 = Vl + (16 * w + 32 * s + 4 * q4 + (fr >> 2)) * A2_P + 8 * (fr & 3); const LAS unsigned char* v1 = s < 4 ? v0 + 16 * A2_P : v0;
#pragma unroll
        for (int dt = 0; dt < 8; ++dt) { const s16x4 lo = tr_read(v0 + dt * 32), hi = tr_read(v1 + dt * 32);
            const bf16x8 Vf = {lo[0], lo[1], lo[2], lo[3], hi[0], hi[1], hi[2], hi[3]};
            o[dt] = __builtin_amdgcn_mfma_f32_16x16x32_bf16(Vf, Pf, o[dt], 0, 0, 0); } }
    const float inv = 1.f / sum;
    float* orow = AO + qrow * 768 + h * 128 + 4 * q4;
#pragma unroll
    for (int dt = 0; dt < 8; ++dt) *(f32x4*)(orow + 16 * dt) = o[dt] * inv;
    if (q4 == 0) ALSE[qrow * 8 + h] = mx + logf(sum);
}

constexpr int PH_PER_LAYER = 13, NPH = 1 + PH_PER_LAYER * DEPTH;
__global__ void __launch_bounds__(NTHR, 2) fwd_kernel(Args args) {
    extern __shared__ __attribute__((aligned(16))) unsigned char lds_raw[];
    LAS unsigned char* lds = (LAS unsigned char*)lds_raw;
    volatile LAS unsigned* MISC = (volatile LAS unsigned*)(lds + MISC_OFF);
    const int tid = threadIdx.x;
    const int G = gridDim.x, blk = blockIdx.x;
    const int lo = args.ph_lo, hi = args.ph_hi;
    unsigned char* ws = args.ws;
    if (tid < 64) MISC[tid] = 0u;
    __syncthreads();
    XcdBarrier bar; bar.bar = (unsigned*)(ws + WS_CTL) + CW_BAR; bar.x = 0; bar.st = nullptr;
    if (hi - lo > 1) bar = xcd_barrier_post((unsigned*)(ws + WS_CTL) + CW_BAR, MISC + 8);
#define IN(k) (lo <= (k) && (k) < hi)
#define FRESH() int tidl = tid; unsigned wz_ = 0; asm volatile("" : "+v"(tidl), "+s"(wz_)); unsigned char* wsl = ws + wz_
#define SEAM(k) do { if (IN(k) && IN((k) + 1)) xcd_barrier(bar); } while (0)

    if (IN(0)) { FRESH(); p0_prologue(args, wsl, lds, blk, G, tidl); }
    SEAM(0);
    for (int l = 0; l < DEPTH; ++l) {
        const int pb = 1 + PH_PER_LAYER * l;
        const float* gains = args.in[I_GAINS] + (size_t)l * 6 * D;
#pragma unroll
        for (int f = 0; f < 2; ++f) {
            const int p0 = pb + (f ? 10 : 0);
            if (IN(p0)) {
                FRESH(); pg8::Gemm g{(const bf16_t*)(wsl + WS_H), (const bf16_t*)(wsl + WS_WGU) + (size_t)(l * 2 + f) * NGU * D, M, NGU, D};
                pg8::EpiSwiGLU E{(bf16_t*)(wsl + WS_ACT), DFF};
                GemmOrder S; S.init(M, NGU, G, blk); pg8::gemm_phase<pg8::EpiSwiGLU, GemmOrder, true, true>(lds, g, S, E, tidl);
                conv_slot(args, wsl, l + 1, l * 3 + f, (unsigned)G, lds, MISC, tidl);
            }
            SEAM(p0);
            if (IN(p0 + 1)) {
                FRESH(); pg8::Gemm g{(const bf16_t*)(wsl + WS_ACT), (const bf16_t*)(wsl + WS_WD) + (size_t)(l * 2 + f) * D * DFF, M, D, DFF}; GemmOrder S; S.init(M, D, G, blk);
                pg8::EpiBf16P E{(bf16_t*)(wsl + WS_Y), D};
                pg8::gemm_phase<pg8::EpiBf16P, GemmOrder, true, true>(lds, g, S, E, tidl);
            }
            SEAM(p0 + 1);
            if (IN(p0 + 2)) {
                const bool last = (f == 1 && l == DEPTH - 1);
                if (f == 1) { FRESH(); conv_slot(args, wsl, l + 1, 15, 0u, lds, MISC, tidl); }
                FRESH(); bf16_t* X = (bf16_t*)(wsl + WS_X); const bf16_t* Yb = (const bf16_t*)(wsl + WS_Y); bf16_t* Hb = (bf16_t*)(wsl + WS_H);
                const float* gpre = f == 0 ? gains + 2 * D : (last ? gains : args.in[I_GAINS] + (size_t)(l + 1) * 6 * D); const float* gpost = gains + (f ? 5 : 1) * D;
                if (f == 0 && l == 0) thin_phase<true, false>(args.in[I_X], X, Yb, gpost, 0.5f, gpre, Hb, blk, G, tidl);
                else if (last) thin_phase<false, true>(X, args.out, Yb, gpost, 0.5f, gpre, (bf16_t*)nullptr, blk, G, tidl);
                else thin_phase<false, false>(X, X, Yb, gpost, 0.5f, gpre, Hb, blk, G, tidl);
            }
            SEAM(p0 + 2);
            if (f == 1) break;
            if (IN(pb + 3)) {
                FRESH(); pg8::Gemm g{(const bf16_t*)(wsl + WS_H), (const bf16_t*)(wsl + WS_WIN) + (size_t)l * NINP * D, M, NINP, D}; GemmOrder S; S.init(M, NINP, G, blk);
                pg8::EpiBf16P E{(bf16_t*)(wsl + WS_PROJ), NINP};
                pg8::gemm_phase<pg8::EpiBf16P, GemmOrder, true, true>(lds, g, S, E, tidl);
            }
            SEAM(pb + 3);
            if (IN(pb + 4)) { FRESH();
                ssm_local(args, wsl, l, blk, G, tidl, lds);
                for (int u = blk; u < 768; u += G) dn_chunk_prep(args, wsl, l, u, lds, tidl); }
            SEAM(pb + 4);
            if (IN(pb + 5)) {
                FRESH(); const int lane = tidl & 63, wave = __builtin_amdgcn_readfirstlane(tidl >> 6), gw = blk * NWAVES + wave, ngw = G * NWAVES;
                if (blk < 24) { dn_scan_wg2(wsl, blk >> 1, blk & 1, lds, tidl); }
                if (blk >= 24) for (int wu = (blk - 24) * NWAVES + wave; wu < 4096; wu += (G - 24) * NWAVES) ssm_final_unit(args, wsl, l, wu, lds + wave * SSM_WLDS, lane);
                __syncthreads();
                if (blk >= 24) for (int u = blk - 24; u < 1152; u += G - 24) attn_unit_mfma(args, wsl, u, lds, tidl);
                conv_slot(args, wsl, l + 1, l * 3 + 2, (unsigned)G, lds, MISC, tidl);
            }
            SEAM(pb + 5);
            if (IN(pb + 6)) {
                if (blk >= 64) { FRESH(); for (int u = blk - 64; u < 768; u += G - 64) dn_out_unit(wsl, u, tidl); }
                FRESH(); pg8::Gemm g{(const bf16_t*)(wsl + WS_YGB), (const bf16_t*)(wsl + WS_WGLU) + (size_t)l * 512 * 512, M, 512, 512}; GemmOrder S; S.init(M, 512, G, blk);
                pg8::EpiF32 E{(float*)(wsl + WS_Z), 512};
                pg8::gemm_phase<pg8::EpiF32, GemmOrder, true, true>(lds, g, S, E, tidl);
            }
            SEAM(pb + 6);
            if (IN(pb + 7)) { FRESH(); mix_phase(args, wsl, l, blk, G, tidl);
            }
            SEAM(pb + 7);
            if (IN(pb + 8)) {
                FRESH(); pg8::Gemm g{(const bf16_t*)(wsl + WS_MIX), (const bf16_t*)(wsl + WS_WOUT) + (size_t)l * D * D, M, D, D}; GemmOrder S; S.init(M, D, G, blk);
                pg8::EpiBf16P E{(bf16_t*)(wsl + WS_Y), D};
                pg8::gemm_phase<pg8::EpiBf16P, GemmOrder, true, true>(lds, g, S, E, tidl);
            }
            SEAM(pb + 8);
            if (IN(pb + 9)) { FRESH(); bf16_t* X = (bf16_t*)(wsl + WS_X); thin_phase<false, false>(X, X, (const bf16_t*)(wsl + WS_Y), gains + 3 * D, 1.0f, gains + 4 * D, (bf16_t*)(wsl + WS_H), blk, G, tidl); }
            SEAM(pb + 9);
        }
    }
#undef IN
#undef SEAM
}

#ifndef MK_ONE_LAUNCH
#define MK_ONE_LAUNCH 1
#endif
extern "C" void kernel_launch(void* const* d_in, const int* in_sizes, int n_in, void* d_out, int out_size, void* d_ws, size_t ws_size, hipStream_t stream) {
    static int grid = 0;
    if (grid == 0) {
        if (n_in != N_IN || in_sizes[0] != M * D || out_size != M * D || ws_size < WS_END) { fprintf(stderr, "kernel_launch: unexpected shapes (n_in %d, in0 %d, out %d, ws %zu, need %zu)\n", n_in, n_in > 0 ? in_sizes[0] : -1, out_size, ws_size, (size_t)WS_END); grid = -1; return; }
        int dev = 0, cus = 0, per_cu = 0;
        if (hipGetDevice(&dev) != hipSuccess || hipDeviceGetAttribute(&cus, hipDeviceAttributeMultiprocessorCount, dev) != hipSuccess) { grid = -1; return; }
        if (hipFuncSetAttribute((const void*)fwd_kernel, hipFuncAttributeMaxDynamicSharedMemorySize, LDS_BYTES) != hipSuccess) { fprintf(stderr, "kernel_launch: hipFuncSetAttribute failed\n"); grid = -1; return; }
        if (hipOccupancyMaxActiveBlocksPerMultiprocessor(&per_cu, (const void*)fwd_kernel, NTHR, LDS_BYTES) != hipSuccess || per_cu < 1) fprintf(stderr, "kernel_launch: occupancy query reports %d\n", per_cu);
        (void)hipGetLastError();
        if (cus != 256) { fprintf(stderr, "kernel_launch: built for a 256-CU device (got %d)\n", cus); grid = -1; return; }
        grid = cus;
    }
    if (grid < 0) return;
    (void)hipMemsetAsync((char*)d_ws + WS_CTL, 0, CTL_ZERO_BYTES, stream);
    Args a{};
    for (int i = 0; i < N_IN; ++i) a.in[i] = (const float*)d_in[i];
    a.out = (float*)d_out; a.ws = (unsigned char*)d_ws;
#if MK_ONE_LAUNCH
    a.ph_lo = 0; a.ph_hi = NPH;
    hipLaunchKernelGGL(fwd_kernel, dim3(grid), dim3(NTHR), LDS_BYTES, stream, a);
#else
    for (int p = 0; p < NPH; ++p) { a.ph_lo = p; a.ph_hi = p + 1; hipLaunchKernelGGL(fwd_kernel, dim3(grid), dim3(NTHR), LDS_BYTES, stream, a); }
#endif
}
```

Before: 7.261 ms.

## Use MFMA for SSM C-projection, bf16 attention outputs, and batch loads across mixer phases

The SSM final unit now computes Re(C s) with bf16 MFMA, using a hi/lo split of C to keep precision, in place of a scalar LDS dot-product loop. Both SSM scan loops now use packed f32x2 complex arithmetic with batched LDS loads. The attention branch writes its outputs in bf16 rather than fp32, the mix phase fuses its eight wave reductions into one shuffle pass, and the DeltaNet conv and attention K/V staging load more data per thread before storing. These changes target scalar ALU cost, memory traffic and load latency, at the cost of rounding the states and attention outputs to bf16.

```diff
diff --git a/kernel.hip b/kernel.hip
--- a/kernel.hip
+++ b/kernel.hip
@@ -327,6 +327,7 @@
     return v;
 }
 __device__ __forceinline__ unsigned pk2(float lo, float hi) { return pg8::cvt_pk_bf16(lo, hi); }
+__device__ __forceinline__ f32x4 zero_acc() { float z = 0.f; asm volatile("" : "+v"(z)); return (f32x4){z, z, z, z}; }
 __device__ __forceinline__ float bf_lo(unsigned w) { return __uint_as_float(w << 16); }
 __device__ __forceinline__ float bf_hi(unsigned w) { return __uint_as_float(w & 0xffff0000u); }
 __device__ __forceinline__ float sigmoidf_(float x) { return 1.0f / (1.0f + expf(-x)); }
@@ -457,38 +458,53 @@
         { float t0[8], t1[8]; bf8_to_f32(ub0, t0); bf8_to_f32(ub1, t1);
           ubuf[lane * 4 + 0] = (f32x4){t0[0], t0[1], t0[2], t0[3]}; ubuf[lane * 4 + 1] = (f32x4){t0[4], t0[5], t0[6], t0[7]}; ubuf[lane * 4 + 2] = (f32x4){t1[0], t1[1], t1[2], t1[3]}; ubuf[lane * 4 + 3] = (f32x4){t1[4], t1[5], t1[6], t1[7]}; }
         LDS_WAIT(); asm volatile("" ::: "memory");
-        float sr = 0.f, si = 0.f;
-#pragma unroll 4
-        for (int t = 0; t < 64; ++t) { float bur = 0.f, bui = 0.f;
-#pragma unroll
-            for (int q = 0; q < 4; ++q) { const f32x4 u = ubuf[t * 4 + q];
-#pragma unroll
-                for (int e = 0; e < 4; ++e) { bur += bbr[4 * q + e] * u[e]; bui += bbi[4 * q + e] * u[e]; } }
-            const float nr = ar * sr - ai * si + bur, ni = ar * si + ai * sr + bui; sr = nr; si = ni;
-        }
-        E[(size_t)wu * 64 + lane] = (f32x2){sr, si};
+        f32x2 bb[16];
+#pragma unroll
+        for (int e = 0; e < 16; ++e) bb[e] = (f32x2){bbr[e], bbi[e]};
+        f32x2 sv = {0.f, 0.f}; const f32x2 la = {ar, ar}, lb = {-ai, ai};
+        for (int tg = 0; tg < 8; ++tg) { f32x4 ug[8][4];
+#pragma unroll
+            for (int tt = 0; tt < 8; ++tt)
+#pragma unroll
+                for (int q = 0; q < 4; ++q) ug[tt][q] = ubuf[(tg * 8 + tt) * 4 + q];
+            __builtin_amdgcn_sched_barrier(0);
+#pragma unroll
+            for (int tt = 0; tt < 8; ++tt) { f32x2 bu0 = {0.f, 0.f}, bu1 = {0.f, 0.f};
+#pragma unroll
+                for (int q = 0; q < 4; ++q) { const f32x4 u = ug[tt][q];
+                    bu0 += bb[4 * q + 0] * (f32x2){u[0], u[0]}; bu1 += bb[4 * q + 1] * (f32x2){u[1], u[1]}; bu0 += bb[4 * q + 2] * (f32x2){u[2], u[2]}; bu1 += bb[4 * q + 3] * (f32x2){u[3], u[3]}; }
+                sv = la * sv + lb * (f32x2){sv.y, sv.x} + (bu0 + bu1); } }
+        E[(size_t)wu * 64 + lane] = sv;
         LDS_WAIT(); asm volatile("" ::: "memory");
     }
 }
 __device__ __forceinline__ float gelu_tanh(float y) { return 0.5f * y * (1.0f + tanhf(0.7978845608028654f * (y + 0.044715f * y * y * y))); }
-constexpr int SSM_WLDS = 4096 + 8 * 65 * 8 + 16 * 65 * 8;
+typedef short bf16x8s __attribute__((ext_vector_type(8)));
+constexpr int SSM_WLDS = 4096 + 16 * 288;
 __device__ __forceinline__ void ssm_final_unit(const Args& a, unsigned char* ws, int l, int wu, LAS unsigned char* wlds, int lane) {
     const bf16_t* proj = (const bf16_t*)(ws + WS_PROJ); const f32x2* E = (const f32x2*)(ws + WS_SSME);
     float* YG = (float*)(ws + WS_YG); bf16_t* YGB = (bf16_t*)(ws + WS_YGB);
-    LAS f32x4* ubuf = (LAS f32x4*)wlds; LAS f32x2* sbuf = (LAS f32x2*)(wlds + 4096); LAS f32x2* cbuf = sbuf + 8 * 65;
-    const int b = wu >> 11, g = (wu >> 6) & 31, ch = wu & 63;
+    LAS f32x4* ubuf = (LAS f32x4*)wlds; LAS unsigned char* sH = wlds + 4096;
+    const int b = wu >> 11, g = (wu >> 6) & 31, ch = wu & 63, fr = lane & 15, q4 = lane >> 4;
     const size_t row0 = (size_t)b * SEQ + ch * 64;
     const bf16_t* up = proj + row0 * NINP + PC_SSM + g * 16;
     const u32x4 ub0 = *(const u32x4*)(up + (size_t)lane * NINP), ub1 = *(const u32x4*)(up + (size_t)lane * NINP + 8);
     float ar, ai, cr, ci; ssm_lambda(a, l, g, lane, ar, ai, cr, ci);
-    float bbr[16], bbi[16];
+    f32x2 bb[16];
     { const f32x4* br = (const f32x4*)(a.in[I_BRE] + ((size_t)(l * 32 + g) * 64 + lane) * 16); const f32x4* bi = (const f32x4*)(a.in[I_BIM] + ((size_t)(l * 32 + g) * 64 + lane) * 16);
 #pragma unroll
       for (int q = 0; q < 4; ++q) { const f32x4 x = br[q], y = bi[q];
 #pragma unroll
-          for (int e = 0; e < 4; ++e) { bbr[4 * q + e] = cr * x[e] - ci * y[e]; bbi[4 * q + e] = cr * y[e] + ci * x[e]; } } }
-#pragma unroll
-    for (int c = 0; c < 16; ++c) cbuf[c * 65 + lane] = (f32x2){a.in[I_CRE][((size_t)(l * 32 + g) * 16 + c) * 64 + lane], a.in[I_CIM][((size_t)(l * 32 + g) * 16 + c) * 64 + lane]};
+          for (int e = 0; e < 4; ++e) bb[4 * q + e] = (f32x2){cr * x[e] - ci * y[e], cr * y[e] + ci * x[e]}; } }
+    bf16x8s Ah[4], Al[4];
+    { const float* cre = a.in[I_CRE] + ((size_t)(l * 32 + g) * 16 + fr) * 64 + 4 * q4; const float* cim = a.in[I_CIM] + ((size_t)(l * 32 + g) * 16 + fr) * 64 + 4 * q4;
+#pragma unroll
+      for (int ks = 0; ks < 4; ++ks) { const f32x4 xr = *(const f32x4*)(cre + 16 * ks), xi = *(const f32x4*)(cim + 16 * ks);
+          const float v[8] = {xr[0], -xi[0], xr[1], -xi[1], xr[2], -xi[2], xr[3], -xi[3]}; u32x4 wh, wl; unsigned hh[4], ll[4];
+#pragma unroll
+          for (int i = 0; i < 4; ++i) { hh[i] = pk2(v[2 * i], v[2 * i + 1]); ll[i] = pk2(v[2 * i] - bf_lo(hh[i]), v[2 * i + 1] - bf_hi(hh[i])); }
+          wh.x = hh[0]; wh.y = hh[1]; wh.z = hh[2]; wh.w = hh[3]; wl.x = ll[0]; wl.y = ll[1]; wl.z = ll[2]; wl.w = ll[3];
+          Ah[ks] = __builtin_bit_cast(bf16x8s, wh); Al[ks] = __builtin_bit_cast(bf16x8s, wl); } }
     { float t0[8], t1[8]; bf8_to_f32(ub0, t0); bf8_to_f32(ub1, t1);
       ubuf[lane * 4 + 0] = (f32x4){t0[0], t0[1], t0[2], t0[3]}; ubuf[lane * 4 + 1] = (f32x4){t0[4], t0[5], t0[6], t0[7]}; ubuf[lane * 4 + 2] = (f32x4){t1[0], t1[1], t1[2], t1[3]}; ubuf[lane * 4 + 3] = (f32x4){t1[4], t1[5], t1[6], t1[7]}; }
     float pr = ar, pi = ai;
@@ -496,61 +512,89 @@
     for (int q = 0; q < 6; ++q) { const float nr = pr * pr - pi * pi, ni = 2.f * pr * pi; pr = nr; pi = ni; }
     float sr = 0.f, si = 0.f;
     { const f32x2* e = E + (size_t)(wu - ch) * 64 + lane;
-#pragma unroll 4
-      for (int m2 = 0; m2 < ch; ++m2) { const f32x2 ev = e[(size_t)m2 * 64]; const float nr = pr * sr - pi * si + ev.x, ni = pr * si + pi * sr + ev.y; sr = nr; si = ni; } }
-    const int c = lane & 15, tq = lane >> 4;
-    const float dsk = a.in[I_SD][l * 512 + g * 16 + c];
+      for (int m0 = 0; m0 < ch; m0 += 16) { f32x2 ev[16];
+#pragma unroll
+          for (int i = 0; i < 16; ++i) { const int mm = m0 + i < ch ? m0 + i : ch - 1; ev[i] = e[(size_t)mm * 64]; }
+#pragma unroll
+          for (int i = 0; i < 16; ++i) if (m0 + i < ch) { const float nr = pr * sr - pi * si + ev[i].x, ni = pr * si + pi * sr + ev[i].y; sr = nr; si = ni; } } }
+    const f32x4 dsk = *(const f32x4*)(a.in[I_SD] + l * 512 + g * 16 + 4 * q4);
+    f32x2 sv = {sr, si}; const f32x2 la = {ar, ar}, lb = {-ai, ai};
     LDS_WAIT(); asm volatile("" ::: "memory");
-    for (int tg = 0; tg < 8; ++tg) {
-#pragma unroll
-        for (int tt = 0; tt < 8; ++tt) { float bur = 0.f, bui = 0.f;
-#pragma unroll
-            for (int q = 0; q < 4; ++q) { const f32x4 u = ubuf[(tg * 8 + tt) * 4 + q];
-#pragma unroll
-                for (int e = 0; e < 4; ++e) { bur += bbr[4 * q + e] * u[e]; bui += bbi[4 * q + e] * u[e]; } }
-            const float nr = ar * sr - ai * si + bur, ni = ar * si + ai * sr + bui; sr = nr; si = ni;
-            sbuf[tt * 65 + lane] = (f32x2){sr, si};
-        }
+    for (int tile = 0; tile < 4; ++tile) {
+#pragma unroll
+        for (int hg = 0; hg < 2; ++hg) { f32x4 ug[8][4];
+#pragma unroll
+            for (int tt = 0; tt < 8; ++tt)
+#pragma unroll
+                for (int q = 0; q < 4; ++q) ug[tt][q] = ubuf[(tile * 16 + hg * 8 + tt) * 4 + q];
+            __builtin_amdgcn_sched_barrier(0);
+#pragma unroll
+            for (int tt = 0; tt < 8; ++tt) { f32x2 bu0 = {0.f, 0.f}, bu1 = {0.f, 0.f};
+#pragma unroll
+                for (int q = 0; q < 4; ++q) { const f32x4 u = ug[tt][q];
+                    bu0 += bb[4 * q + 0] * (f32x2){u[0], u[0]}; bu1 += bb[4 * q + 1] * (f32x2){u[1], u[1]}; bu0 += bb[4 * q + 2] * (f32x2){u[2], u[2]}; bu1 += bb[4 * q + 3] * (f32x2){u[3], u[3]}; }
+                sv = la * sv + lb * (f32x2){sv.y, sv.x} + (bu0 + bu1);
+                *(LAS unsigned*)(sH + (hg * 8 + tt) * 288 + lane * 4) = pk2(sv.x, sv.y); } }
         LDS_WAIT(); asm volatile("" ::: "memory");
-        float y0 = 0.f, y1 = 0.f;
-#pragma unroll 8
-        for (int p = 0; p < 64; ++p) { const f32x2 cc = cbuf[c * 65 + p]; const f32x2 s0 = sbuf[tq * 65 + p], s1 = sbuf[(tq + 4) * 65 + p];
-            y0 += cc.x * s0.x - cc.y * s0.y; y1 += cc.x * s1.x - cc.y * s1.y; }
+        bf16x8s Bh[4];
+#pragma unroll
+        for (int ks = 0; ks < 4; ++ks) Bh[ks] = *(const LAS bf16x8s*)(sH + fr * 288 + ks * 64 + q4 * 16);
+        const f32x4 u4 = ubuf[(tile * 16 + fr) * 4 + q4];
+        f32x4 acc = zero_acc(), acc2 = zero_acc();
+#pragma unroll
+        for (int ks = 0; ks < 4; ++ks) { acc = __builtin_amdgcn_mfma_f32_16x16x32_bf16(Ah[ks], Bh[ks], acc, 0, 0, 0); acc2 = __builtin_amdgcn_mfma_f32_16x16x32_bf16(Al[ks], Bh[ks], acc2, 0, 0, 0); }
+        acc = acc + acc2;
+        f32x4 vo;
+#pragma unroll
+        for (int r = 0; r < 4; ++r) { const float yv = acc[r] + dsk[r] * u4[r];
+            const float zz = 0.7978845608028654f * (yv + 0.044715f * yv * yv * yv), th = 1.0f - 2.0f * __builtin_amdgcn_rcpf(__expf(2.0f * zz) + 1.0f); vo[r] = 0.5f * yv * (1.0f + th); }
+        const size_t oidx = (row0 + tile * 16 + fr) * 512 + g * 16 + 4 * q4;
+        *(f32x4*)(YG + oidx) = vo; u32x2 wb; wb.x = pk2(vo[0], vo[1]); wb.y = pk2(vo[2], vo[3]); *(u32x2*)(YGB + oidx) = wb;
         LDS_WAIT(); asm volatile("" ::: "memory");
-        const float yy[2] = {y0, y1};
-#pragma unroll
-        for (int j = 0; j < 2; ++j) { const int t = tg * 8 + tq + 4 * j; const float u = ((LAS float*)ubuf)[t * 16 + c]; const float v = gelu_tanh(yy[j] + dsk * u);
-            YG[(row0 + t) * 512 + g * 16 + c] = v; YGB[(row0 + t) * 512 + g * 16 + c] = (bf16_t)(pk2(v, 0.f) & 0xffffu); }
-    }
-    LDS_WAIT(); asm volatile("" ::: "memory");
+    }
 }
 
 __device__ __forceinline__ void mix_phase(const Args& a, unsigned char* ws, int l, int blk, int G, int tid) {
     const int lane = tid & 63, wave = __builtin_amdgcn_readfirstlane(tid >> 6), gw = blk * NWAVES + wave, ngw = G * NWAVES;
     const bf16_t* proj = (const bf16_t*)(ws + WS_PROJ); const float* YG = (const float*)(ws + WS_YG); const float* Z = (const float*)(ws + WS_Z);
-    const float* DO = (const float*)(ws + WS_DO); const float* AO = (const float*)(ws + WS_AO); const float* ALSE = (const float*)(ws + WS_ALSE);
+    const float* DO = (const float*)(ws + WS_DO); const bf16_t* AO = (const bf16_t*)(ws + WS_AO); const float* ALSE = (const float*)(ws + WS_ALSE);
     bf16_t* MIX = (bf16_t*)(ws + WS_MIX);
     const float* glub = a.in[I_GLUB] + l * 512; const float* sg = a.in[I_SGAIN] + l * 512; const float* dng = a.in[I_DNG] + l * 128; const float* atg = a.in[I_ATG] + l * 768;
     for (int m = gw; m < M; m += ngw) {
-        { float v[8]; float ss = 0.f; const f32x4* yp = (const f32x4*)(YG + (size_t)m * 512 + 8 * lane); const f32x4* zp = (const f32x4*)(Z + (size_t)m * 512 + 8 * lane); const f32x4* bp = (const f32x4*)(glub + 8 * lane);
-#pragma unroll
-          for (int q = 0; q < 2; ++q) { const f32x4 y = yp[q], z = zp[q], bb = bp[q];
-#pragma unroll
-              for (int e = 0; e < 4; ++e) { v[4 * q + e] = y[e] * sigmoidf_(z[e] + bb[e]); ss += v[4 * q + e] * v[4 * q + e]; } }
-          const float r = rsqrtf(wave_sum(lane, ss) * (1.f / 512.f) + EPS); const f32x4* gp = (const f32x4*)(sg + 8 * lane); const f32x4 g0 = gp[0], g1 = gp[1];
+        const f32x4* yp = (const f32x4*)(YG + (size_t)m * 512 + 8 * lane); const f32x4* zp = (const f32x4*)(Z + (size_t)m * 512 + 8 * lane);
+        const f32x4 y0 = yp[0], y1 = yp[1], z0 = zp[0], z1 = zp[1];
+        f32x2 od[6]; unsigned zw[6], aw[6][3]; float ls[6][3];
+#pragma unroll
+        for (int h = 0; h < 6; ++h) { od[h] = *(const f32x2*)(DO + (size_t)m * 768 + h * 128 + 2 * lane); zw[h] = *(const unsigned*)(proj + (size_t)m * NINP + PC_DZ + h * 128 + 2 * lane);
+#pragma unroll
+            for (int g3 = 0; g3 < 3; ++g3) { ls[h][g3] = ALSE[((size_t)g3 * M + m) * 8 + h]; aw[h][g3] = *(const unsigned*)(AO + ((size_t)g3 * M + m) * 768 + h * 128 + 2 * lane); } }
+        const f32x4* bp = (const f32x4*)(glub + 8 * lane); const f32x4 b0 = bp[0], b1 = bp[1];
+        float red[8];
+        float v[8];
+#pragma unroll
+        for (int e = 0; e < 4; ++e) { v[e] = y0[e] * sigmoidf_(z0[e] + b0[e]); v[4 + e] = y1[e] * sigmoidf_(z1[e] + b1[e]); }
+        red[0] = 0.f;
+#pragma unroll
+        for (int e = 0; e < 8; ++e) red[0] += v[e] * v[e];
+#pragma unroll
+        for (int h = 0; h < 6; ++h) red[1 + h] = od[h].x * od[h].x + od[h].y * od[h].y;
+        float oa[6][2]; red[7] = 0.f;
+#pragma unroll
+        for (int h = 0; h < 6; ++h) { const float mx = fmaxf(ls[h][0], fmaxf(ls[h][1], ls[h][2])); const float w0 = __expf(ls[h][0] - mx), w1 = __expf(ls[h][1] - mx), w2 = __expf(ls[h][2] - mx), inv = 1.f / (w0 + w1 + w2);
+            oa[h][0] = (w0 * bf_lo(aw[h][0]) + w1 * bf_lo(aw[h][1]) + w2 * bf_lo(aw[h][2])) * inv; oa[h][1] = (w0 * bf_hi(aw[h][0]) + w1 * bf_hi(aw[h][1]) + w2 * bf_hi(aw[h][2])) * inv;
+            red[7] += oa[h][0] * oa[h][0] + oa[h][1] * oa[h][1]; }
+#pragma unroll
+        for (int o = 1; o < 64; o <<= 1) {
+#pragma unroll
+            for (int i = 0; i < 8; ++i) red[i] += shx(lane, red[i], o); }
+        { const float r = rsqrtf(red[0] * (1.f / 512.f) + EPS); const f32x4* gp = (const f32x4*)(sg + 8 * lane); const f32x4 g0 = gp[0], g1 = gp[1];
           u32x4 w; w.x = pk2(v[0] * r * g0.x, v[1] * r * g0.y); w.y = pk2(v[2] * r * g0.z, v[3] * r * g0.w); w.z = pk2(v[4] * r * g1.x, v[5] * r * g1.y); w.w = pk2(v[6] * r * g1.z, v[7] * r * g1.w);
           *(u32x4*)(MIX + (size_t)m * D + 8 * lane) = w; }
-#pragma unroll
-        for (int h = 0; h < 6; ++h) { const f32x2 o = *(const f32x2*)(DO + (size_t)m * 768 + h * 128 + 2 * lane); const unsigned zw = *(const unsigned*)(proj + (size_t)m * NINP + PC_DZ + h * 128 + 2 * lane); const f32x2 z = {bf_lo(zw), bf_hi(zw)};
-            const float r = rsqrtf(wave_sum(lane, o.x * o.x + o.y * o.y) * (1.f / 128.f) + EPS); const f32x2 g = *(const f32x2*)(dng + 2 * lane);
-            *(unsigned*)(MIX + (size_t)m * D + 512 + h * 128 + 2 * lane) = pk2(o.x * r * g.x * siluf_(z.x), o.y * r * g.y * siluf_(z.y)); }
-        { float oa[6][2]; float ss = 0.f;
-#pragma unroll
-          for (int h = 0; h < 6; ++h) { const float l0 = ALSE[(size_t)m * 8 + h], l1 = ALSE[(size_t)(M + m) * 8 + h], l2 = ALSE[(size_t)(2 * M + m) * 8 + h];
-              const float mx = fmaxf(l0, fmaxf(l1, l2)); const float w0 = expf(l0 - mx), w1 = expf(l1 - mx), w2 = expf(l2 - mx), inv = 1.f / (w0 + w1 + w2);
-              const f32x2 a0 = *(const f32x2*)(AO + (size_t)m * 768 + h * 128 + 2 * lane), a1 = *(const f32x2*)(AO + (size_t)(M + m) * 768 + h * 128 + 2 * lane), a2 = *(const f32x2*)(AO + (size_t)(2 * M + m) * 768 + h * 128 + 2 * lane);
-              oa[h][0] = (w0 * a0.x + w1 * a1.x + w2 * a2.x) * inv; oa[h][1] = (w0 * a0.y + w1 * a1.y + w2 * a2.y) * inv; ss += oa[h][0] * oa[h][0] + oa[h][1] * oa[h][1]; }
-          const float r = rsqrtf(wave_sum(lane, ss) * (1.f / 768.f) + EPS);
+        { const f32x2 g = *(const f32x2*)(dng + 2 * lane);
+#pragma unroll
+          for (int h = 0; h < 6; ++h) { const float r = rsqrtf(red[1 + h] * (1.f / 128.f) + EPS);
+              *(unsigned*)(MIX + (size_t)m * D + 512 + h * 128 + 2 * lane) = pk2(od[h].x * r * g.x * siluf_(bf_lo(zw[h])), od[h].y * r * g.y * siluf_(bf_hi(zw[h]))); } }
+        { const float r = rsqrtf(red[7] * (1.f / 768.f) + EPS);
 #pragma unroll
           for (int h = 0; h < 6; ++h) { const f32x2 g = *(const f32x2*)(atg + h * 128 + 2 * lane);
               *(unsigned*)(MIX + (size_t)m * D + 1280 + h * 128 + 2 * lane) = pk2(oa[h][0] * r * g.x, oa[h][1] * r * g.y); } }
@@ -572,18 +616,21 @@
     bf16_t* AT = (bf16_t*)(ws + WS_DAT) + (size_t)unit * 4096; float* UD = (float*)(ws + WS_DUD) + (size_t)unit * 8192; float* CD = (float*)(ws + WS_DCD);
     const float* cw = a.in[I_CONVW] + (size_t)l * 4 * 2304;
     __syncthreads();
-    { const int d = tid & 127, c0 = 16 * (tid >> 7); float xin[3][19], wv[3][4];
-#pragma unroll
-      for (int w3 = 0; w3 < 3; ++w3) { const int chn = w3 * 768 + h * 128 + d;
-#pragma unroll
-          for (int i = 0; i < 4; ++i) wv[w3][i] = cw[i * 2304 + chn];
-#pragma unroll
-          for (int i = 0; i < 19; ++i) xin[w3][i] = (t0 + c0 - 3 + i >= 0) ? __uint_as_float((unsigned)proj[(row0 + c0 - 3 + i) * NINP + PC_DQKV + chn] << 16) : 0.f; }
+    { const int d2 = tid & 63, c0 = 8 * (tid >> 6); unsigned xin[3][11]; float wv[3][4][2];
+#pragma unroll
+      for (int w3 = 0; w3 < 3; ++w3) { const int chn = w3 * 768 + h * 128 + 2 * d2;
+#pragma unroll
+          for (int i = 0; i < 4; ++i) { const f32x2 w2 = *(const f32x2*)(cw + i * 2304 + chn); wv[w3][i][0] = w2.x; wv[w3][i][1] = w2.y; }
+#pragma unroll
+          for (int i = 0; i < 11; ++i) xin[w3][i] = (t0 + c0 - 3 + i >= 0) ? *(const unsigned*)(proj + (row0 + c0 - 3 + i) * NINP + PC_DQKV + chn) : 0u; }
 #pragma unroll
       for (int w3 = 0; w3 < 3; ++w3) { LAS float* dst = w3 == 0 ? qs : (w3 == 1 ? ks : vs);
 #pragma unroll
-          for (int c = 0; c < 16; ++c) { const float acc = wv[w3][0] * xin[w3][c] + wv[w3][1] * xin[w3][c + 1] + wv[w3][2] * xin[w3][c + 2] + wv[w3][3] * xin[w3][c + 3];
-              dst[(c0 + c) * 129 + d] = acc * __builtin_amdgcn_rcpf(1.0f + __builtin_amdgcn_exp2f(-1.44269504089f * acc)); } } }
+          for (int c = 0; c < 8; ++c) {
+              const float a0 = wv[w3][0][0] * bf_lo(xin[w3][c]) + wv[w3][1][0] * bf_lo(xin[w3][c + 1]) + wv[w3][2][0] * bf_lo(xin[w3][c + 2]) + wv[w3][3][0] * bf_lo(xin[w3][c + 3]);
+              const float a1 = wv[w3][0][1] * bf_hi(xin[w3][c]) + wv[w3][1][1] * bf_hi(xin[w3][c + 1]) + wv[w3][2][1] * bf_hi(xin[w3][c + 2]) + wv[w3][3][1] * bf_hi(xin[w3][c + 3]);
+              dst[(c0 + c) * 129 + 2 * d2] = a0 * __builtin_amdgcn_rcpf(1.0f + __builtin_amdgcn_exp2f(-1.44269504089f * a0));
+              dst[(c0 + c) * 129 + 2 * d2 + 1] = a1 * __builtin_amdgcn_rcpf(1.0f + __builtin_amdgcn_exp2f(-1.44269504089f * a1)); } } }
     if (wave == 0) { const size_t row = row0 + lane; const float av = __uint_as_float((unsigned)proj[row * NINP + PC_DA + h] << 16), bv = __uint_as_float((unsigned)proj[row * NINP + PC_DB + h] << 16);
         const float x = av + a.in[I_DTB][l * 6 + h]; const float sp = fmaxf(x, 0.f) + log1pf(expf(-fabsf(x))); float g = -expf(a.in[I_ALOG][l * 6 + h]) * sp;
 #pragma unroll
@@ -613,7 +660,7 @@
     __syncthreads();
     LAS float* Am = qs;
     for (int job = wave; job < 32; job += NWAVES) { const int kind = job >> 4, ti = (job >> 2) & 3, tj = job & 3;
-        f32x4 acc = {0.f, 0.f, 0.f, 0.f};
+        f32x4 acc = zero_acc();
         if (ti >= tj) { const LAS unsigned char* ab = (kind ? qb : kb) + (16 * ti + fr) * 288 + q4 * 16; const LAS unsigned char* bb = kb + (16 * tj + fr) * 288 + q4 * 16;
 #pragma unroll
             for (int k4 = 0; k4 < 4; ++k4) acc = __builtin_amdgcn_mfma_f32_16x16x32_bf16(*(const LAS bf16x8*)(ab + k4 * 64), *(const LAS bf16x8*)(bb + k4 * 64), acc, 0, 0, 0); }
@@ -726,7 +773,7 @@
     __builtin_amdgcn_sched_barrier(0);
     f32x4 o[4]; float* DO = (float*)(ws + WS_DO);
 #pragma unroll
-    for (int mt = 0; mt < 4; ++mt) o[mt] = (f32x4){0.f, 0.f, 0.f, 0.f};
+    for (int mt = 0; mt < 4; ++mt) o[mt] = zero_acc();
 #pragma unroll
     for (int k4 = 0; k4 < 4; ++k4)
 #pragma unroll
@@ -749,13 +796,16 @@
     const bf16_t* proj = (const bf16_t*)(ws + WS_PROJ);
     const int gi = unit / 384, rem = unit % 384, b = rem / 192, h = (rem >> 5) % 6, idx = rem & 31;
     const int dl = gi == 0 ? 1 : (gi == 1 ? 4 : 16), r = idx % dl, qb = idx / dl, i0 = qb * 128;
-    float* AO = (float*)(ws + WS_AO) + (size_t)gi * M * 768; float* ALSE = (float*)(ws + WS_ALSE) + (size_t)gi * M * 8;
+    bf16_t* AO = (bf16_t*)(ws + WS_AO) + (size_t)gi * M * 768; float* ALSE = (float*)(ws + WS_ALSE) + (size_t)gi * M * 8;
     LAS unsigned char* Kl = lds + A2_K; LAS unsigned char* Vl = lds + A2_V; LAS float* biasT = (LAS float*)(lds + A2_BIAS);
     __syncthreads();
-    for (int it = tid; it < 256 * 16; it += NTHR) { const int kk = it >> 4, c8 = it & 15, j = i0 - 128 + kk;
-        u32x4 kw = {0u, 0u, 0u, 0u}, vw = {0u, 0u, 0u, 0u};
-        if (j >= 0) { const size_t row = (size_t)b * SEQ + (size_t)j * dl + r; kw = *(const u32x4*)(proj + row * NINP + PC_AK + h * 128 + 8 * c8); vw = *(const u32x4*)(proj + row * NINP + PC_AV + h * 128 + 8 * c8); }
-        *(LAS u32x4*)(Kl + kk * A2_P + c8 * 16) = kw; *(LAS u32x4*)(Vl + kk * A2_P + c8 * 16) = vw; }
+    { u32x4 kw[8], vw[8];
+#pragma unroll
+      for (int i = 0; i < 8; ++i) { const int it = tid + NTHR * i, kk = it >> 4, c8 = it & 15, j = i0 - 128 + kk; const int jj = j < 0 ? 0 : j;
+          const size_t row = (size_t)b * SEQ + (size_t)jj * dl + r; kw[i] = *(const u32x4*)(proj + row * NINP + PC_AK + h * 128 + 8 * c8); vw[i] = *(const u32x4*)(proj + row * NINP + PC_AV + h * 128 + 8 * c8); }
+#pragma unroll
+      for (int i = 0; i < 8; ++i) { const int it = tid + NTHR * i, kk = it >> 4, c8 = it & 15;
+          *(LAS u32x4*)(Kl + kk * A2_P + c8 * 16) = kw[i]; *(LAS u32x4*)(Vl + kk * A2_P + c8 * 16) = vw[i]; } }
     if (tid < 129) { const int dist = tid * dl; int bucket;
         if (dist < 16) bucket = dist; else { const float lg = 16.f + logf((float)dist / 16.f) / 4.852030263919617f * 16.f; bucket = (int)lg; bucket = bucket > 31 ? 31 : bucket; }
         biasT[tid] = a.in[I_RELB][bucket * 6 + h]; }
@@ -767,7 +817,7 @@
     __syncthreads();
     f32x4 sc9[9]; float mx = -1e30f;
 #pragma unroll
-    for (int t = 0; t < 9; ++t) { f32x4 acc = {0.f, 0.f, 0.f, 0.f}; const LAS unsigned char* kr = Kl + (16 * (w + t) + fr) * A2_P + q4 * 16;
+    for (int t = 0; t < 9; ++t) { f32x4 acc = zero_acc(); const LAS unsigned char* kr = Kl + (16 * (w + t) + fr) * A2_P + q4 * 16;
 #pragma unroll
         for (int ks = 0; ks < 4; ++ks) acc = __builtin_amdgcn_mfma_f32_16x16x32_bf16(*(const LAS bf16x8*)(kr + ks * 64), Qf[ks], acc, 0, 0, 0);
 #pragma unroll
@@ -783,7 +833,7 @@
     sum += shx(lane, sum, 16); sum += shx(lane, sum, 32);
     f32x4 o[8];
 #pragma unroll
-    for (int dt = 0; dt < 8; ++dt) o[dt] = (f32x4){0.f, 0.f, 0.f, 0.f};
+    for (int dt = 0; dt < 8; ++dt) o[dt] = zero_acc();
     const f32x4 z4 = {0.f, 0.f, 0.f, 0.f};
 #pragma unroll
     for (int s = 0; s < 5; ++s) { const bf16x8 Pf = pack8(sc9[2 * s], s < 4 ? sc9[2 * s + 1] : z4);
@@ -793,9 +843,9 @@
             const bf16x8 Vf = {lo[0], lo[1], lo[2], lo[3], hi[0], hi[1], hi[2], hi[3]};
             o[dt] = __builtin_amdgcn_mfma_f32_16x16x32_bf16(Vf, Pf, o[dt], 0, 0, 0); } }
     const float inv = 1.f / sum;
-    float* orow = AO + qrow * 768 + h * 128 + 4 * q4;
-#pragma unroll
-    for (int dt = 0; dt < 8; ++dt) *(f32x4*)(orow + 16 * dt) = o[dt] * inv;
+    bf16_t* orow = AO + qrow * 768 + h * 128 + 4 * q4;
+#pragma unroll
+    for (int dt = 0; dt < 8; ++dt) { u32x2 w; w.x = pk2(o[dt][0] * inv, o[dt][1] * inv); w.y = pk2(o[dt][2] * inv, o[dt][3] * inv); *(u32x2*)(orow + 16 * dt) = w; }
     if (q4 == 0) ALSE[qrow * 8 + h] = mx + logf(sum);
 }
 
```

Result: faster. 6.780 ms (-6.6%).
